# Kernel optimization log

Hardware: AMD Instinct MI355X
Metric: run time of the kernel (lower is better)

## Reference

```python
import math
import jax, jax.numpy as jnp
from jax import lax
import numpy as np


D_MODEL = 1024
BATCH = 16
SEQ = 2048
DEPTH = 1

D_MIX = D_MODEL
HEAD_DIM = 64
N_ATTN_HEADS = 8
N_KV_GROUPS = 2
HEADS_PER_GROUP = N_ATTN_HEADS // N_KV_GROUPS
D_ATTN = N_ATTN_HEADS * HEAD_DIM
D_KV = N_KV_GROUPS * HEAD_DIM
N_BRANCH = 3
D_CONV = D_MIX - D_ATTN
CONV_WIDTH = 3
CMP_BLOCK = 32
CMP_STRIDE = 16
CMP_HIDDEN = 256
SEL_BLOCK = 64
SEL_TOPK = 16
N_LOCAL_FORCED = 2
WINDOW = 512
Q_CHUNK = 32
N_BUCKETS = 32
MAX_DISTANCE = 128
D_FF = -(-(8 * D_MODEL // 3) // 256) * 256
D_IN_PROJ = D_ATTN + 6 * D_KV + N_BRANCH * N_ATTN_HEADS + 3 * D_CONV
EPS = 1e-6
NEG_INF = -1e30
FORCED_SCORE = 1e6


def rms_norm(x, gain):
    x32 = x.astype(jnp.float32)
    y = x32 * lax.rsqrt(jnp.mean(x32 * x32, axis=-1, keepdims=True) + EPS)
    return y.astype(x.dtype) * gain


def t5_bucket(rel):
    n = jnp.maximum(rel, 0)
    max_exact = N_BUCKETS // 2
    nf = jnp.maximum(n, 1).astype(jnp.float32)
    large = max_exact + (jnp.log(nf / max_exact) / math.log(MAX_DISTANCE / max_exact)
                         * (N_BUCKETS - max_exact)).astype(jnp.int32)
    return jnp.where(n < max_exact, n, jnp.minimum(large, N_BUCKETS - 1))


def head_bias(table, rel):
    b = table[t5_bucket(rel)]
    return jnp.moveaxis(b, -1, 0).reshape((N_KV_GROUPS, HEADS_PER_GROUP) + tuple(rel.shape))


def masked_softmax(logits, mask):
    logits = jnp.where(mask, logits.astype(jnp.float32), NEG_INF)
    p = jax.nn.softmax(logits, axis=-1)
    return p * jnp.any(mask, axis=-1, keepdims=True)


def nsa_mixer(q, k_c, v_c, k_s, v_s, k_w, v_w, gate_logits, q_gain, k_cmp_gain, k_sel_gain,
              k_win_gain, cmp_pos_k, cmp_pos_v, w_ck1, w_ck2, w_cv1, w_cv2, rel_bias_table):
    bsz, seq = q.shape[0], q.shape[1]
    G, HPG, DH = N_KV_GROUPS, HEADS_PER_GROUP, HEAD_DIM
    scale = DH ** -0.5
    t_pos = np.arange(seq)

    q = rms_norm(q.reshape(bsz, seq, G, HPG, DH), q_gain).transpose(0, 2, 3, 1, 4)

    def kv_heads(a):
        return a.reshape(bsz, seq, G, DH).transpose(0, 2, 1, 3)

    n_cmp = (seq - CMP_BLOCK) // CMP_STRIDE + 1
    cmp_start = np.arange(n_cmp) * CMP_STRIDE
    cmp_end = cmp_start + CMP_BLOCK - 1
    cmp_idx = cmp_start[:, None] + np.arange(CMP_BLOCK)[None, :]

    def compress(a, pos_emb, w1, w2):
        blocks = kv_heads(a)[:, :, cmp_idx] + pos_emb
        flat = blocks.reshape(bsz, G, n_cmp, CMP_BLOCK * DH)
        return jnp.dot(jax.nn.silu(jnp.dot(flat, w1)), w2)

    kc = rms_norm(compress(k_c, cmp_pos_k, w_ck1, w_ck2), k_cmp_gain)
    vc = compress(v_c, cmp_pos_v, w_cv1, w_cv2)
    rel_c = t_pos[:, None] - cmp_end[None, :]
    logits_c = jnp.einsum('bghsd,bgnd->bghsn', q, kc) * scale + head_bias(rel_bias_table, rel_c)
    p_c = masked_softmax(logits_c, jnp.asarray(rel_c >= 0))
    o_c = jnp.einsum('bghsn,bgnd->bghsd', p_c.astype(vc.dtype), vc)

    n_sel = seq // SEL_BLOCK
    top_k = min(SEL_TOPK, n_sel)
    sel_start = np.arange(n_sel) * SEL_BLOCK
    overlap = np.clip(np.minimum(cmp_end[:, None], sel_start[None, :] + SEL_BLOCK - 1)
                      - np.maximum(cmp_start[:, None], sel_start[None, :]) + 1, 0, None) / CMP_STRIDE
    p_slc = jnp.einsum('bghsn,nj->bgsj', p_c, jnp.asarray(overlap, jnp.float32))
    dist_blk = (t_pos // SEL_BLOCK)[:, None] - np.arange(n_sel)[None, :]
    valid = dist_blk >= 0
    forced = (np.arange(n_sel)[None, :] == 0) | (valid & (dist_blk < N_LOCAL_FORCED))
    score = jnp.where(valid, jnp.where(forced, FORCED_SCORE, p_slc), NEG_INF)
    sel_idx = lax.top_k(score, top_k)[1]

    k_blocks = rms_norm(kv_heads(k_s), k_sel_gain).reshape(bsz, G, n_sel, SEL_BLOCK, DH)
    v_blocks = kv_heads(v_s).reshape(bsz, G, n_sel, SEL_BLOCK, DH)
    tab_g = rel_bias_table.reshape(N_BUCKETS, G, HPG)
    b_ar = jnp.arange(bsz)[:, None, None, None]
    g_ar = jnp.arange(G)[None, :, None, None]
    n_tok = top_k * SEL_BLOCK

    pad = ((0, 0), (0, 0), (WINDOW, 0), (0, 0))
    kwin = jnp.pad(rms_norm(kv_heads(k_w), k_win_gain), pad)
    vwin = jnp.pad(kv_heads(v_w), pad)
    span = WINDOW + Q_CHUNK
    rel_w = WINDOW + np.arange(Q_CHUNK)[:, None] - np.arange(span)[None, :]
    bias_w = head_bias(rel_bias_table, rel_w)

    def chunk(ci):
        s0 = ci * Q_CHUNK
        t_q = s0 + jnp.arange(Q_CHUNK)
        qc = lax.dynamic_slice_in_dim(q, s0, Q_CHUNK, axis=3)
        idx = lax.dynamic_slice_in_dim(sel_idx, s0, Q_CHUNK, axis=2)
        kg = k_blocks[b_ar, g_ar, idx].reshape(bsz, G, Q_CHUNK, n_tok, DH)
        vg = v_blocks[b_ar, g_ar, idx].reshape(bsz, G, Q_CHUNK, n_tok, DH)
        key_pos = (idx[..., None] * SEL_BLOCK + jnp.arange(SEL_BLOCK)).reshape(bsz, G, Q_CHUNK, n_tok)
        rel_s = t_q[None, None, :, None] - key_pos
        bias_s = jnp.moveaxis(tab_g[t5_bucket(rel_s), g_ar], -1, 2)
        logits_s = jnp.einsum('bghqd,bgqkd->bghqk', qc, kg) * scale + bias_s
        p_s = masked_softmax(logits_s, (rel_s >= 0)[:, :, None])
        o_s = jnp.einsum('bghqk,bgqkd->bghqd', p_s.astype(vg.dtype), vg)
        kw = lax.dynamic_slice_in_dim(kwin, s0, span, axis=2)
        vw = lax.dynamic_slice_in_dim(vwin, s0, span, axis=2)
        key_pos_w = s0 - WINDOW + jnp.arange(span)
        rel = t_q[:, None] - key_pos_w[None, :]
        mask_w = (rel >= 0) & (rel < WINDOW) & (key_pos_w[None, :] >= 0)
        logits_w = jnp.einsum('bghqd,bgkd->bghqk', qc, kw) * scale + bias_w
        p_w = masked_softmax(logits_w, mask_w)
        o_w = jnp.einsum('bghqk,bgkd->bghqd', p_w.astype(vw.dtype), vw)
        return o_s, o_w

    o_s, o_w = lax.map(chunk, jnp.arange(seq // Q_CHUNK))

    def unchunk(o):
        return jnp.moveaxis(o, 0, 3).reshape(bsz, G, HPG, seq, DH)

    gates = jax.nn.sigmoid(gate_logits.reshape(bsz, seq, G, HPG, N_BRANCH)).transpose(0, 2, 3, 1, 4)
    o = gates[..., 0:1] * o_c + gates[..., 1:2] * unchunk(o_s) + gates[..., 2:3] * unchunk(o_w)
    return o.transpose(0, 3, 1, 2, 4).reshape(bsz, seq, D_ATTN)


def short_conv_mixer(b_gate, c_gate, xt, conv_w):
    seq = xt.shape[1]
    u = c_gate * xt
    u_pad = jnp.pad(u, ((0, 0), (CONV_WIDTH - 1, 0), (0, 0)))
    conv = sum(u_pad[:, k:k + seq] * conv_w[k] for k in range(CONV_WIDTH))
    return b_gate * conv


def swiglu(h, w1, w3, w2):
    return jnp.dot(jax.nn.silu(jnp.dot(h, w1)) * jnp.dot(h, w3), w2)


def setup_inputs(seed: int = 0) -> dict:
    key = jax.random.key(seed)
    ks = jax.random.split(key, 25)
    L = DEPTH

    def nrm(k, shape, s):
        return jax.random.normal(k, shape, jnp.float32) * s

    def gain(k, shape):
        return 1.0 + nrm(k, shape, 0.02)

    return {
        "x": nrm(ks[0], (BATCH, SEQ, D_MODEL), 1.0),
        "c": nrm(ks[1], (BATCH, D_MODEL), 1.0),
        "w_ada": nrm(ks[2], (L, D_MODEL, 6 * D_MODEL), 0.5 * D_MODEL ** -0.5),
        "b_ada": nrm(ks[3], (L, 6 * D_MODEL), 0.02),
        "norm1_gain": gain(ks[4], (L, D_MODEL)),
        "w_in": nrm(ks[5], (L, D_MODEL, D_IN_PROJ), D_MODEL ** -0.5),
        "q_gain": gain(ks[6], (L, HEAD_DIM)),
        "k_cmp_gain": gain(ks[7], (L, HEAD_DIM)),
        "k_sel_gain": gain(ks[8], (L, HEAD_DIM)),
        "k_win_gain": gain(ks[9], (L, HEAD_DIM)),
        "cmp_pos_k": nrm(ks[10], (L, CMP_BLOCK, HEAD_DIM), 0.1),
        "cmp_pos_v": nrm(ks[11], (L, CMP_BLOCK, HEAD_DIM), 0.1),
        "w_ck1": nrm(ks[12], (L, CMP_BLOCK * HEAD_DIM, CMP_HIDDEN), (CMP_BLOCK * HEAD_DIM) ** -0.5),
        "w_ck2": nrm(ks[13], (L, CMP_HIDDEN, HEAD_DIM), CMP_HIDDEN ** -0.5),
        "w_cv1": nrm(ks[14], (L, CMP_BLOCK * HEAD_DIM, CMP_HIDDEN), (CMP_BLOCK * HEAD_DIM) ** -0.5),
        "w_cv2": nrm(ks[15], (L, CMP_HIDDEN, HEAD_DIM), CMP_HIDDEN ** -0.5),
        "rel_bias_table": nrm(ks[16], (N_BUCKETS, N_ATTN_HEADS), 0.5),
        "conv_w": nrm(ks[17], (L, CONV_WIDTH, D_CONV), CONV_WIDTH ** -0.5),
        "attn_out_gain": gain(ks[18], (L, D_ATTN)),
        "conv_out_gain": gain(ks[19], (L, D_CONV)),
        "w_out": nrm(ks[20], (L, D_MIX, D_MODEL), D_MIX ** -0.5),
        "norm2_gain": gain(ks[21], (L, D_MODEL)),
        "w_ff1": nrm(ks[22], (L, D_MODEL, D_FF), D_MODEL ** -0.5),
        "w_ff3": nrm(ks[23], (L, D_MODEL, D_FF), D_MODEL ** -0.5),
        "w_ff2": nrm(ks[24], (L, D_FF, D_MODEL), D_FF ** -0.5),
    }


def reference(x, c, w_ada, b_ada, norm1_gain, w_in, q_gain, k_cmp_gain, k_sel_gain, k_win_gain,
              cmp_pos_k, cmp_pos_v, w_ck1, w_ck2, w_cv1, w_cv2, rel_bias_table, conv_w,
              attn_out_gain, conv_out_gain, w_out, norm2_gain, w_ff1, w_ff3, w_ff2):
    split_points = np.cumsum([D_ATTN] + [D_KV] * 6 + [N_BRANCH * N_ATTN_HEADS] + [D_CONV] * 3)[:-1].tolist()
    for layer in range(DEPTH):
        mod = jnp.dot(jax.nn.silu(c), w_ada[layer]) + b_ada[layer]
        shift1, scale1, gate1, shift2, scale2, gate2 = jnp.split(mod[:, None, :], 6, axis=-1)

        h = rms_norm(x, norm1_gain[layer]) * (1 + scale1) + shift1
        proj = jnp.dot(h, w_in[layer])
        q, k_c, v_c, k_s, v_s, k_w, v_w, gate_logits, b_gate, c_gate, xt = jnp.split(proj, split_points, axis=-1)
        y_attn = nsa_mixer(q, k_c, v_c, k_s, v_s, k_w, v_w, gate_logits, q_gain[layer],
                           k_cmp_gain[layer], k_sel_gain[layer], k_win_gain[layer],
                           cmp_pos_k[layer], cmp_pos_v[layer], w_ck1[layer], w_ck2[layer],
                           w_cv1[layer], w_cv2[layer], rel_bias_table)
        y_conv = short_conv_mixer(b_gate, c_gate, xt, conv_w[layer])
        y = jnp.concatenate([rms_norm(y_attn, attn_out_gain[layer]),
                             rms_norm(y_conv, conv_out_gain[layer])], axis=-1)
        x = x + gate1 * jnp.dot(y, w_out[layer])

        h2 = rms_norm(x, norm2_gain[layer]) * (1 + scale2) + shift2
        x = x + gate2 * swiglu(h2, w_ff1[layer], w_ff3[layer], w_ff2[layer])
    return x
```

## Files before the change

### kernel.hip

```cpp
#include <hip/hip_runtime.h>
#include <cstdio>
#include <cstdint>

constexpr int DM = 1024, NB = 16, SEQ = 2048, MTOK = NB * SEQ, HD = 64, NH = 8;
constexpr int NPROJ = 2840, DFF = 2816, NCMP = 127;
constexpr float EPSF = 1e-6f;

typedef _Float16 h16;
typedef _Float16 h16x4 __attribute__((ext_vector_type(4)));
typedef _Float16 h16x8 __attribute__((ext_vector_type(8)));
typedef __bf16 bf16x8_t __attribute__((ext_vector_type(8)));

constexpr size_t MiB = 1u << 20;
constexpr size_t WS_CTL = 0;
constexpr size_t WS_MOD = 1 * MiB;
constexpr size_t WS_BIAS13 = 1 * MiB + 512 * 1024;
constexpr size_t WS_SSQ2 = 2 * MiB;
constexpr size_t WS_KCNH = 4 * MiB;
constexpr size_t WS_KCNL = 4 * MiB + 512 * 1024;
constexpr size_t WS_VCC = 5 * MiB;
constexpr size_t WS_GATES = 6 * MiB;
constexpr size_t WS_A1H = 40 * MiB, WS_A1L = 104 * MiB;
constexpr size_t WS_QH = 168 * MiB, WS_QL = 200 * MiB;
constexpr size_t WS_KCH = 232 * MiB, WS_KCL = 240 * MiB, WS_VC = 248 * MiB, WS_KS = 256 * MiB, WS_VS = 264 * MiB, WS_KW = 272 * MiB, WS_VW = 280 * MiB;
constexpr size_t WS_BCX = 292 * MiB;
constexpr size_t WS_Y = 40 * MiB;
constexpr size_t WS_A2 = 232 * MiB;
constexpr size_t WS_U = 296 * MiB;
constexpr size_t WS_X1H = 168 * MiB;
constexpr size_t WS_END = 472 * MiB;

struct Params {
    const float *x, *c, *w_ada, *b_ada, *norm1_gain, *w_in, *q_gain, *k_cmp_gain, *k_sel_gain, *k_win_gain, *cmp_pos_k, *cmp_pos_v,
        *w_ck1, *w_ck2, *w_cv1, *w_cv2, *rel_bias, *conv_w, *attn_out_gain, *conv_out_gain, *w_out, *norm2_gain, *w_ff1, *w_ff3, *w_ff2;
    float* out;
    unsigned char* ws;
};

#define DEVI __device__ __forceinline__

DEVI float wsum(float v) {
#pragma unroll
    for (int o = 32; o > 0; o >>= 1) v += __shfl_xor(v, o);
    return v;
}
DEVI float wmax(float v) {
#pragma unroll
    for (int o = 32; o > 0; o >>= 1) v = fmaxf(v, __shfl_xor(v, o));
    return v;
}
DEVI float siluf(float v) { return v / (1.f + expf(-v)); }
DEVI float sigmf(float v) { return 1.f / (1.f + expf(-v)); }
DEVI float sigm_fast(float v) { return __builtin_amdgcn_rcpf(1.f + __builtin_amdgcn_exp2f(-1.4426950408889634f * v)); }
DEVI float silu_fast(float v) { return v * sigm_fast(v); }
DEVI int t5_bucket(int n) {
    if (n < 16) return n;
    int large = 16 + (int)(logf((float)n / 16.f) / 2.0794415416798357f * 16.f);
    return large < 31 ? large : 31;
}

namespace fg {
#define FG_LAS __attribute__((address_space(3)))
typedef float f32x4 __attribute__((ext_vector_type(4)));
typedef unsigned u32x4 __attribute__((ext_vector_type(4)));
typedef unsigned u32x2 __attribute__((ext_vector_type(2)));
constexpr int BM = 256, BK = 64, HALF = 128, HTB = HALF * BK * 2, STAGE_BYTES = 8 * HTB, NXCD = 8, WGM = 8;
__host__ __device__ __forceinline__ int lds_byte(int r, int c) { const int st = (r >> 4) * 2 + (c >> 5), rr = r & 15, cc = c & 31, ob = rr * 64 + cc * 2; return st * 1024 + (ob ^ (((ob >> 9) & 1) << 5)); }
__host__ __device__ __forceinline__ void stage_rc(int b, int& R, int& C) { const int st = b / 1024, sb = b % 1024, swz = sb ^ (((sb >> 9) & 1) << 5); R = (st >> 1) * 16 + swz / 64; C = (st & 1) * 32 + (swz % 64) / 2; }
__host__ __device__ __forceinline__ int perm32(int rho) { const int n = rho >> 4, i = rho & 15; return 8 * (i >> 2) + 4 * n + (i & 3); }
struct Unit { int pm, pn; };
struct Gemm {
    const h16* A; const h16* A2; const h16* Bt; int M, N, K, lda; size_t hstepA; int ldb;
    DEVI const char* a_tile(const Unit& u) const { return A2 ? (const char*)((u.pn & 1) ? A2 : A) + (size_t)u.pm * 2 * hstepA + (size_t)(u.pn >> 1) * K * 2 : (const char*)A + (size_t)u.pm * 2 * hstepA; }
    DEVI const char* b_tile(const Unit& u) const { return A2 ? (const char*)Bt + (size_t)(u.pn & 1) * 2 * HALF * ldb * 2 + (size_t)(u.pn >> 1) * K * 2 : (const char*)Bt + (size_t)u.pn * 2 * HALF * ldb * 2; }
};
struct StaticOrder {
    int nM, nN, nwg, G, c;
    __host__ __device__ void init(int M, int N, int G_, int c_) { nM = M / BM; nN = N / BM; nwg = nM * nN; G = G_; c = c_; }
    __host__ __device__ bool next(int i, Unit& u) const {
        const long L = (long)i * G + c; if (L >= nwg) return false;
        int wgid = (int)L; { const int q = nwg / NXCD, r = nwg % NXCD, xcd = wgid % NXCD, off = wgid / NXCD; wgid = (xcd < r ? xcd * (q + 1) : r * (q + 1) + (xcd - r) * q) + off; }
        const int nig = WGM * nN, gid = wgid / nig, fm = gid * WGM, gsz = (nM - fm) < WGM ? (nM - fm) : WGM;
        u.pm = fm + ((wgid % nig) % gsz); u.pn = (wgid % nig) / gsz; return true;
    }
};
#ifndef FG_ALIGN
#define FG_ALIGN true
#endif
#ifndef FG_SP2
#define FG_SP2 true
#endif
template <class Epi, bool ALIGN_EPI = FG_ALIGN, bool SP2 = FG_SP2>
DEVI void gemm_phase(FG_LAS unsigned char* lds, const Gemm g, const StaticOrder& S, const Epi& E) {
    const int tid = threadIdx.x, wid = __builtin_amdgcn_readfirstlane(tid >> 6), lane = tid & 63, wr = wid >> 2, wc = wid & 3, fr = lane & 15, fq = lane >> 4;
    const int K = g.K, nt = K / BK;
    unsigned voffA[2], voffB[2];
#pragma unroll
    for (int i = 0; i < 2; ++i) { int R, C; stage_rc(tid * 16 + i * 8192, R, C); const int Rb = Epi::PERM ? ((R & ~31) + perm32(R & 31)) : R;
        voffA[i] = (unsigned)(R * g.lda + C) * 2u; voffB[i] = (unsigned)(Rb * g.ldb + C) * 2u; }
    const size_t kstep = (size_t)(BK * 2);
    const size_t hstepA = g.hstepA, hstepB = (size_t)HALF * g.ldb * 2;
    const unsigned ldsw = (unsigned)wid * 1024u;
    const int aoff = lds_byte(wr * 64 + fr, fq * 8), boff = lds_byte(wc * 32 + fr, fq * 8);
#define FG_SA(b, h) (((b) * 2 + (h)) * HTB)
#define FG_SB(b, h) ((4 + (b) * 2 + (h)) * HTB)
#define FG_STAGE(bufoff, gbase, voff) do { _Pragma("unroll") for (int _i = 0; _i < 2; ++_i) \
        __builtin_amdgcn_global_load_lds((const unsigned*)((const char*)(gbase) + (voff)[_i]), (FG_LAS unsigned*)(lds + (bufoff) + ldsw + _i * 8192), 16, 0, 0); } while (0)
#define FG_LDA(dst, b, h) do { _Pragma("unroll") for (int m = 0; m < 4; ++m) _Pragma("unroll") for (int k = 0; k < 2; ++k) dst[m][k] = *(const FG_LAS h16x8*)(lds + FG_SA(b, h) + aoff + m * 2048 + k * 1024); } while (0)
#define FG_LDB(dst, b, h) do { _Pragma("unroll") for (int n = 0; n < 2; ++n) _Pragma("unroll") for (int k = 0; k < 2; ++k) dst[n][k] = *(const FG_LAS h16x8*)(lds + FG_SB(b, h) + boff + n * 2048 + k * 1024); } while (0)
#define FG_MMA(ai, bj, At, Bt) do { __builtin_amdgcn_s_setprio(1); _Pragma("unroll") for (int m = 0; m < 4; ++m) _Pragma("unroll") for (int n = 0; n < 2; ++n) _Pragma("unroll") for (int k = 0; k < 2; ++k) \
        acc[ai][bj][m][n] = __builtin_amdgcn_mfma_f32_16x16x32_f16(Bt[n][k], At[m][k], acc[ai][bj][m][n], 0, 0, 0); __builtin_amdgcn_s_setprio(0); } while (0)
#define FG_WAIT_V(n) asm volatile("s_waitcnt vmcnt(" #n ")" ::: "memory")
#define FG_WAIT_L(n) asm volatile("s_waitcnt lgkmcnt(" #n ")" ::: "memory")
#define FG_BAR __builtin_amdgcn_s_barrier()
#define FG_SCHED __builtin_amdgcn_sched_barrier(0)
    Unit cur, nxt; int ui = 0;
    if (!S.next(0, cur)) return;
    f32x4 acc[2][2][4][2];
#pragma unroll
    for (int a = 0; a < 2; ++a)
#pragma unroll
        for (int b = 0; b < 2; ++b)
#pragma unroll
            for (int m = 0; m < 4; ++m)
#pragma unroll
                for (int n = 0; n < 2; ++n) acc[a][b][m][n] = (f32x4){0.f, 0.f, 0.f, 0.f};
    h16x8 At[4][2], B0[2][2], B1[2][2];
    const char* cA = g.a_tile(cur); const char* cB = g.b_tile(cur);
    if constexpr (SP2) {
        FG_STAGE(FG_SB(0, 0), cB, voffB); FG_STAGE(FG_SB(0, 1), cB + hstepB, voffB); FG_STAGE(FG_SA(0, 0), cA, voffA); FG_STAGE(FG_SA(0, 1), cA + hstepA, voffA);
        if (wr == 1) FG_BAR;
        FG_WAIT_V(2); FG_BAR;
        FG_STAGE(FG_SB(1, 0), cB + kstep, voffB); FG_STAGE(FG_SA(1, 0), cA + kstep, voffA); FG_STAGE(FG_SB(1, 1), cB + hstepB + kstep, voffB);
        FG_WAIT_V(6); FG_BAR;
    } else {
        FG_STAGE(FG_SB(0, 0), cB, voffB); FG_STAGE(FG_SA(0, 0), cA, voffA); FG_STAGE(FG_SB(0, 1), cB + hstepB, voffB); FG_STAGE(FG_SA(0, 1), cA + hstepA, voffA);
        if (wr == 1) FG_BAR;
        FG_WAIT_V(4); FG_BAR;
        FG_STAGE(FG_SB(1, 0), cB + kstep, voffB); FG_STAGE(FG_SA(1, 0), cA + kstep, voffA); FG_STAGE(FG_SB(1, 1), cB + hstepB + kstep, voffB);
        FG_WAIT_V(6); FG_BAR;
    }
    for (;;) {
        const bool has_next = S.next(ui + 1, nxt);
        const char* nA = has_next ? g.a_tile(nxt) : cA; const char* nB = has_next ? g.b_tile(nxt) : cB;
        for (int t = 0; t < nt; t += 2) {
            const bool last = (t == nt - 2);
            const char* a1 = cA + (size_t)(t + 1) * kstep;
            const char* a2 = last ? nA : cA + (size_t)(t + 2) * kstep; const char* b2 = last ? nB : cB + (size_t)(t + 2) * kstep;
            const char* a3 = a2 + kstep; const char* b3 = b2 + kstep;
            if constexpr (SP2) {
            FG_LDB(B0, 0, 0); FG_LDB(B1, 0, 1); FG_SCHED; FG_LDA(At, 0, 0); FG_STAGE(FG_SA(1, 1), a1 + hstepA, voffA);
            FG_WAIT_V(8); FG_WAIT_L(0); FG_BAR; FG_MMA(0, 0, At, B0); FG_MMA(0, 1, At, B1); FG_BAR; FG_SCHED;
            FG_LDA(At, 0, 1); FG_STAGE(FG_SB(0, 0), b2, voffB); FG_STAGE(FG_SB(0, 1), b2 + hstepB, voffB); FG_STAGE(FG_SA(0, 0), a2, voffA);
            FG_WAIT_V(8); FG_WAIT_L(0); FG_BAR; FG_MMA(1, 0, At, B0); FG_MMA(1, 1, At, B1); FG_BAR; FG_SCHED;
            FG_LDB(B0, 1, 0); FG_LDB(B1, 1, 1); FG_SCHED; FG_LDA(At, 1, 0); FG_STAGE(FG_SA(0, 1), a2 + hstepA, voffA);
            FG_WAIT_V(8); FG_WAIT_L(0); FG_BAR; FG_MMA(0, 0, At, B0); FG_MMA(0, 1, At, B1); FG_BAR; FG_SCHED;
            FG_LDA(At, 1, 1); FG_STAGE(FG_SB(1, 0), b3, voffB); FG_STAGE(FG_SB(1, 1), b3 + hstepB, voffB); FG_STAGE(FG_SA(1, 0), a3, voffA);
            FG_WAIT_V(8); FG_WAIT_L(0); FG_BAR; FG_MMA(1, 0, At, B0); FG_MMA(1, 1, At, B1); FG_BAR; FG_SCHED;
            } else {
            FG_LDB(B0, 0, 0); FG_SCHED; FG_LDA(At, 0, 0); FG_STAGE(FG_SA(1, 1), a1 + hstepA, voffA);
            FG_WAIT_L(8); FG_BAR; FG_WAIT_L(0); FG_MMA(0, 0, At, B0); FG_BAR; FG_SCHED;
            FG_LDB(B1, 0, 1); FG_STAGE(FG_SB(0, 0), b2, voffB);
            FG_BAR; FG_WAIT_L(0); FG_MMA(0, 1, At, B1); FG_BAR;
            FG_LDA(At, 0, 1); FG_STAGE(FG_SA(0, 0), a2, voffA);
            FG_BAR; FG_WAIT_L(0); FG_MMA(1, 0, At, B0); FG_BAR; FG_SCHED;
            FG_STAGE(FG_SB(0, 1), b2 + hstepB, voffB);
            FG_WAIT_V(6); FG_BAR; FG_MMA(1, 1, At, B1); FG_BAR;
            FG_LDB(B0, 1, 0); FG_SCHED; FG_LDA(At, 1, 0); FG_STAGE(FG_SA(0, 1), a2 + hstepA, voffA);
            FG_WAIT_L(8); FG_BAR; FG_WAIT_L(0); FG_MMA(0, 0, At, B0); FG_BAR; FG_SCHED;
            FG_LDB(B1, 1, 1); FG_STAGE(FG_SB(1, 0), b3, voffB);
            FG_BAR; FG_WAIT_L(0); FG_MMA(0, 1, At, B1); FG_BAR;
            FG_LDA(At, 1, 1); FG_STAGE(FG_SA(1, 0), a3, voffA);
            FG_BAR; FG_WAIT_L(0); FG_MMA(1, 0, At, B0); FG_BAR; FG_SCHED;
            FG_STAGE(FG_SB(1, 1), b3 + hstepB, voffB);
            FG_WAIT_V(6); FG_BAR; FG_MMA(1, 1, At, B1); FG_BAR;
            }
        }
        if constexpr (ALIGN_EPI) { if (wr == 0) FG_BAR; }
        E(acc, cur, wr, wc, fr, fq);
        if (!has_next) break;
#pragma unroll
        for (int a = 0; a < 2; ++a)
#pragma unroll
            for (int b = 0; b < 2; ++b)
#pragma unroll
                for (int m = 0; m < 4; ++m)
#pragma unroll
                    for (int n = 0; n < 2; ++n) acc[a][b][m][n] = (f32x4){0.f, 0.f, 0.f, 0.f};
        cur = nxt; cA = nA; cB = nB; ++ui;
        if constexpr (ALIGN_EPI) { if (wr == 1) FG_BAR; }
    }
    FG_WAIT_V(0);
    if constexpr (!ALIGN_EPI) { if (wr == 0) FG_BAR; }
    FG_BAR;
#undef FG_SA
#undef FG_SB
#undef FG_STAGE
#undef FG_LDA
#undef FG_LDB
#undef FG_MMA
#undef FG_WAIT_V
#undef FG_WAIT_L
#undef FG_BAR
#undef FG_SCHED
}
}

constexpr size_t WS_WIN = 10 * MiB;
constexpr size_t WS_WOUT = 16 * MiB;
constexpr size_t WS_W13 = 18 * MiB;
constexpr size_t WS_W2 = 29 * MiB;
constexpr size_t WS_WC1 = 35 * MiB;
constexpr size_t WS_POSB = 9 * MiB;
constexpr size_t WS_HID = 104 * MiB;

DEVI int inproj_src(int nrow) {
    const int pn = nrow >> 8, tc = nrow & 255;
    if (pn < 5) { const int gi = 4 * pn + ((tc & 127) >> 5), d = 32 * (tc >> 7) + (tc & 31); return 64 * gi + d; }
    if (pn < 11) return 1304 + 256 * (pn - 5) + tc;
    return tc < 24 ? 1280 + tc : -1;
}
template <class SRC>
DEVI void transpose_item(const SRC& src, int K, h16* WT, float* scr, int item, int nblk, int lane) {
    const int kb = item / nblk, nb = item % nblk, k0 = 64 * kb, n0 = 32 * nb;
    float tv[32];
#pragma unroll
    for (int i = 0; i < 32; ++i) tv[i] = src(k0 + 2 * i + (lane >> 5), n0 + (lane & 31));
#pragma unroll
    for (int i = 0; i < 32; ++i) scr[(2 * i + (lane >> 5)) * 33 + (lane & 31)] = tv[i];
    asm volatile("s_waitcnt lgkmcnt(0)" ::: "memory");
    const int c = lane & 7;
#pragma unroll
    for (int j = 0; j < 4; ++j) { const int n = (lane >> 3) + 8 * j; const float* s = scr + (8 * c) * 33 + n;
        h16x8 o;
#pragma unroll
        for (int q = 0; q < 8; ++q) o[q] = (h16)s[q * 33];
        *(h16x8*)(WT + (size_t)(n0 + n) * K + k0 + 8 * c) = o; }
    asm volatile("s_waitcnt lgkmcnt(0)" ::: "memory");
}
struct SrcWin { const float* W; DEVI float operator()(int k, int n) const { const int s = inproj_src(n); return s < 0 ? 0.f : W[(size_t)k * NPROJ + s]; } };
struct SrcWout { const float *W, *ga, *gc; DEVI float operator()(int k, int n) const { return W[(size_t)k * 1024 + n] * (k < 512 ? ga[k] : gc[k - 512]); } };
struct SrcW13 { const float *W1, *W3; DEVI float operator()(int k, int n) const { const int pn = n >> 8, tc = n & 255; return tc < 128 ? W1[(size_t)k * DFF + 128 * pn + tc] : W3[(size_t)k * DFF + 128 * pn + tc - 128]; } };
struct SrcW2 { const float* W; DEVI float operator()(int k, int n) const { return W[(size_t)k * 1024 + n]; } };
struct SrcWc1 { const float *Wk, *Wv; DEVI float operator()(int k, int n) const { return n < 256 ? Wk[(size_t)k * 256 + n] : Wv[(size_t)k * 256 + n - 256]; } };
struct EF_ffn2 {
    static constexpr bool PERM = true;
    const Params* P;
    DEVI void operator()(const fg::f32x4 (&acc)[2][2][4][2], const fg::Unit& u, int wr, int wc, int fr, int fq) const {
        const Params& p = *P;
        const float* mod = (const float*)(p.ws + WS_MOD);
        const h16* X1 = (const h16*)(p.ws + WS_X1H);
        const int b = (u.pm * 256) >> 11;
#pragma unroll
        for (int bj = 0; bj < 2; ++bj) {
            const int col = u.pn * 256 + 128 * bj + 32 * wc + 8 * fq;
            h16x8 xv[2][4];
#pragma unroll
            for (int ai = 0; ai < 2; ++ai)
#pragma unroll
                for (int m = 0; m < 4; ++m) xv[ai][m] = *(const h16x8*)(X1 + (size_t)(u.pm * 256 + 128 * ai + 64 * wr + 16 * m + fr) * 1024 + col);
            fg::f32x4 g2[2];
#pragma unroll
            for (int n = 0; n < 2; ++n) g2[n] = *(const fg::f32x4*)(mod + b * 6144 + 5120 + col + 4 * n);
#pragma unroll
            for (int ai = 0; ai < 2; ++ai)
#pragma unroll
                for (int m = 0; m < 4; ++m) {
                    float* op = p.out + (size_t)(u.pm * 256 + 128 * ai + 64 * wr + 16 * m + fr) * 1024 + col;
#pragma unroll
                    for (int n = 0; n < 2; ++n) {
                        fg::f32x4 o;
#pragma unroll
                        for (int i = 0; i < 4; ++i) o[i] = (float)xv[ai][m][4 * n + i] + g2[n][i] * acc[ai][bj][m][n][i];
                        *(fg::f32x4*)(op + 4 * n) = o;
                    }
                }
        }
    }
};
DEVI void ph_ffn2_fast(const Params& P, unsigned char* lds_raw) {
    fg::Gemm g{(const h16*)(P.ws + WS_U), nullptr, (const h16*)(P.ws + WS_W2), MTOK, 1024, DFF, DFF, (size_t)128 * DFF * 2, DFF};
    fg::StaticOrder S; S.init(MTOK, 1024, gridDim.x, blockIdx.x);
    EF_ffn2 E{&P};
    fg::gemm_phase<EF_ffn2>((FG_LAS unsigned char*)lds_raw, g, S, E);
}

struct EF_ffn1 {
    static constexpr bool PERM = true;
    const Params* P;
    DEVI void operator()(const fg::f32x4 (&acc)[2][2][4][2], const fg::Unit& u, int wr, int wc, int fr, int fq) const {
        const Params& p = *P;
        const float* bias13 = (const float*)(p.ws + WS_BIAS13);
        const float* SSQ = (const float*)(p.ws + WS_SSQ2);
        h16* U = (h16*)(p.ws + WS_U);
        const int b = (u.pm * 256) >> 11, col = 128 * u.pn + 32 * wc + 8 * fq;
        fg::f32x4 sq[2][4];
#pragma unroll
        for (int ai = 0; ai < 2; ++ai)
#pragma unroll
            for (int m = 0; m < 4; ++m) sq[ai][m] = *(const fg::f32x4*)(SSQ + (size_t)(u.pm * 256 + 128 * ai + 64 * wr + 16 * m + fr) * 16 + 4 * fq);
        fg::f32x4 b1[2], b3[2];
#pragma unroll
        for (int n = 0; n < 2; ++n) { b1[n] = *(const fg::f32x4*)(bias13 + b * 5632 + col + 4 * n); b3[n] = *(const fg::f32x4*)(bias13 + b * 5632 + 2816 + col + 4 * n); }
        float rstd[2][4];
#pragma unroll
        for (int ai = 0; ai < 2; ++ai)
#pragma unroll
            for (int m = 0; m < 4; ++m) {
                float s = (sq[ai][m][0] + sq[ai][m][1]) + (sq[ai][m][2] + sq[ai][m][3]);
                s += __shfl_xor(s, 16); s += __shfl_xor(s, 32);
                rstd[ai][m] = rsqrtf(s * (1.f / 1024.f) + EPSF);
            }
#pragma unroll
        for (int ai = 0; ai < 2; ++ai)
#pragma unroll
            for (int m = 0; m < 4; ++m) {
                const int row = u.pm * 256 + 128 * ai + 64 * wr + 16 * m + fr;
                h16x8 o;
#pragma unroll
                for (int n = 0; n < 2; ++n)
#pragma unroll
                    for (int i = 0; i < 4; ++i) {
                        const float a = rstd[ai][m] * acc[ai][0][m][n][i] + b1[n][i];
                        const float c = rstd[ai][m] * acc[ai][1][m][n][i] + b3[n][i];
                        o[4 * n + i] = (h16)(silu_fast(a) * c);
                    }
                *(h16x8*)(U + (size_t)row * DFF + col) = o;
            }
    }
};
DEVI void ph_ffn1_fast(const Params& P, unsigned char* lds_raw) {
    fg::Gemm g{(const h16*)(P.ws + WS_A2), nullptr, (const h16*)(P.ws + WS_W13), MTOK, 5632, 1024, 1024, (size_t)128 * 1024 * 2, 1024};
    fg::StaticOrder S; S.init(MTOK, 5632, gridDim.x, blockIdx.x);
    EF_ffn1 E{&P};
    fg::gemm_phase<EF_ffn1>((FG_LAS unsigned char*)lds_raw, g, S, E);
}

struct EF_outproj {
    static constexpr bool PERM = true;
    const Params* P;
    DEVI void operator()(const fg::f32x4 (&acc)[2][2][4][2], const fg::Unit& u, int wr, int wc, int fr, int fq) const {
        const Params& p = *P;
        const float* mod = (const float*)(p.ws + WS_MOD);
        h16* A2 = (h16*)(p.ws + WS_A2);
        h16* X1 = (h16*)(p.ws + WS_X1H);
        float* SSQ = (float*)(p.ws + WS_SSQ2);
        const int b = (u.pm * 256) >> 11;
        float ss[2][4];
#pragma unroll
        for (int ai = 0; ai < 2; ++ai)
#pragma unroll
            for (int m = 0; m < 4; ++m) ss[ai][m] = 0.f;
#pragma unroll
        for (int bj = 0; bj < 2; ++bj) {
            const int col = u.pn * 256 + 128 * bj + 32 * wc + 8 * fq;
            fg::f32x4 g1[2], gs[2];
#pragma unroll
            for (int n = 0; n < 2; ++n) {
                g1[n] = *(const fg::f32x4*)(mod + b * 6144 + 2048 + col + 4 * n);
                const fg::f32x4 s2 = *(const fg::f32x4*)(mod + b * 6144 + 4096 + col + 4 * n), n2 = *(const fg::f32x4*)(p.norm2_gain + col + 4 * n);
                gs[n] = n2 * (s2 + 1.f);
            }
#pragma unroll
            for (int ai = 0; ai < 2; ++ai) {
                fg::f32x4 xv[4][2];
#pragma unroll
                for (int m = 0; m < 4; ++m) { const float* xp = p.x + (size_t)(u.pm * 256 + 128 * ai + 64 * wr + 16 * m + fr) * 1024 + col; xv[m][0] = *(const fg::f32x4*)xp; xv[m][1] = *(const fg::f32x4*)(xp + 4); }
#pragma unroll
                for (int m = 0; m < 4; ++m) {
                    const int row = u.pm * 256 + 128 * ai + 64 * wr + 16 * m + fr;
                    h16x8 xh, ah;
#pragma unroll
                    for (int n = 0; n < 2; ++n) {
                        const fg::f32x4 x1 = xv[m][n] + g1[n] * acc[ai][bj][m][n];
                        const fg::f32x4 a = x1 * gs[n];
#pragma unroll
                        for (int i = 0; i < 4; ++i) { xh[4 * n + i] = (h16)x1[i]; ah[4 * n + i] = (h16)a[i]; }
                        ss[ai][m] += (x1[0] * x1[0] + x1[1] * x1[1]) + (x1[2] * x1[2] + x1[3] * x1[3]);
                    }
                    *(h16x8*)(X1 + (size_t)row * 1024 + col) = xh;
                    *(h16x8*)(A2 + (size_t)row * 1024 + col) = ah;
                }
            }
        }
#pragma unroll
        for (int ai = 0; ai < 2; ++ai)
#pragma unroll
            for (int m = 0; m < 4; ++m) {
                float s = ss[ai][m];
                s += __shfl_xor(s, 16); s += __shfl_xor(s, 32);
                if (fq == 0) SSQ[(size_t)(u.pm * 256 + 128 * ai + 64 * wr + 16 * m + fr) * 16 + u.pn * 4 + wc] = s;
            }
    }
};
DEVI void ph_outproj_fast(const Params& P, unsigned char* lds_raw) {
    fg::Gemm g{(const h16*)(P.ws + WS_Y), nullptr, (const h16*)(P.ws + WS_WOUT), MTOK, 1024, 1024, 1024, (size_t)128 * 1024 * 2, 1024};
    fg::StaticOrder S; S.init(MTOK, 1024, gridDim.x, blockIdx.x);
    EF_outproj E{&P};
    fg::gemm_phase<EF_outproj>((FG_LAS unsigned char*)lds_raw, g, S, E);
}

struct EF_inproj {
    static constexpr bool PERM = true;
    const Params* P;
    DEVI void operator()(const fg::f32x4 (&acc)[2][2][4][2], const fg::Unit& u, int wr, int wc, int fr, int fq) const {
        const Params& p = *P;
        const int pn = u.pn;
        if (pn < 5) {
            const int gi = 4 * pn + wc;
            const int kind = gi < 8 ? 0 : 1 + ((gi - 8) >> 1), g = gi & 1;
            const bool normed = (kind == 0 || kind == 3 || kind == 5);
            const float qsc = kind == 0 ? 0.125f * 1.4426950408889634f : 1.f;
            const float* gn = kind == 0 ? p.q_gain : kind == 3 ? p.k_sel_gain : p.k_win_gain;
            fg::f32x4 gv[2][2];
#pragma unroll
            for (int bj = 0; bj < 2; ++bj)
#pragma unroll
                for (int n = 0; n < 2; ++n) gv[bj][n] = normed ? *(const fg::f32x4*)(gn + 32 * bj + 8 * fq + 4 * n) : (fg::f32x4){1.f, 1.f, 1.f, 1.f};
            h16* base = (h16*)(p.ws + (kind == 0 ? WS_QH : kind == 1 ? WS_KCH : kind == 2 ? WS_VC : kind == 3 ? WS_KS : kind == 4 ? WS_VS : kind == 5 ? WS_KW : WS_VW));
#pragma unroll
            for (int ai = 0; ai < 2; ++ai)
#pragma unroll
                for (int m = 0; m < 4; ++m) {
                    const int row = u.pm * 256 + 128 * ai + 64 * wr + 16 * m + fr;
                    float ss = 0.f;
#pragma unroll
                    for (int bj = 0; bj < 2; ++bj)
#pragma unroll
                        for (int n = 0; n < 2; ++n) { const fg::f32x4 v = acc[ai][bj][m][n]; ss += (v[0] * v[0] + v[1] * v[1]) + (v[2] * v[2] + v[3] * v[3]); }
                    ss += __shfl_xor(ss, 16); ss += __shfl_xor(ss, 32);
                    const float rstd = normed ? rsqrtf(ss * (1.f / 64.f) + EPSF) : 1.f;
                    h16* dst = kind == 0 ? base + (size_t)row * 512 + gi * 64 : base + ((size_t)((row >> 11) * 2 + g) * 2048 + (row & 2047)) * 64;
#pragma unroll
                    for (int bj = 0; bj < 2; ++bj) {
                        h16x8 o;
                        if (kind == 4 || kind == 6) {
                            bf16x8_t ob;
#pragma unroll
                            for (int n = 0; n < 2; ++n)
#pragma unroll
                                for (int i = 0; i < 4; ++i) ob[4 * n + i] = (__bf16)acc[ai][bj][m][n][i];
                            o = __builtin_bit_cast(h16x8, ob);
                        } else {
#pragma unroll
                            for (int n = 0; n < 2; ++n)
#pragma unroll
                                for (int i = 0; i < 4; ++i) o[4 * n + i] = (h16)(acc[ai][bj][m][n][i] * (rstd * qsc) * gv[bj][n][i]);
                        }
                        *(h16x8*)(dst + 32 * bj + 8 * fq) = o;
                    }
                }
        } else if (pn < 11) {
            h16* BCX = (h16*)(p.ws + WS_BCX);
#pragma unroll
            for (int ai = 0; ai < 2; ++ai)
#pragma unroll
                for (int m = 0; m < 4; ++m) {
                    const int row = u.pm * 256 + 128 * ai + 64 * wr + 16 * m + fr;
#pragma unroll
                    for (int bj = 0; bj < 2; ++bj) {
                        h16x8 o;
#pragma unroll
                        for (int n = 0; n < 2; ++n)
#pragma unroll
                            for (int i = 0; i < 4; ++i) o[4 * n + i] = (h16)acc[ai][bj][m][n][i];
                        *(h16x8*)(BCX + (size_t)row * 1536 + 256 * (pn - 5) + 128 * bj + 32 * wc + 8 * fq) = o;
                    }
                }
        } else {
            if (wc == 0 && fq < 3) {
                float* GA = (float*)(p.ws + WS_GATES);
#pragma unroll
                for (int ai = 0; ai < 2; ++ai)
#pragma unroll
                    for (int m = 0; m < 4; ++m) {
                        const int row = u.pm * 256 + 128 * ai + 64 * wr + 16 * m + fr;
#pragma unroll
                        for (int n = 0; n < 2; ++n) *(fg::f32x4*)(GA + (size_t)row * 24 + 8 * fq + 4 * n) = acc[ai][0][m][n];
                    }
            }
        }
    }
};
DEVI void ph_inproj_fast(const Params& P, unsigned char* lds_raw) {
    fg::Gemm g{(const h16*)(P.ws + WS_A1H), nullptr, (const h16*)(P.ws + WS_WIN), MTOK, 3072, 1024, 1024, (size_t)128 * 1024 * 2, 1024};
    fg::StaticOrder S; S.init(MTOK, 3072, gridDim.x, blockIdx.x);
    EF_inproj E{&P};
    fg::gemm_phase<EF_inproj>((FG_LAS unsigned char*)lds_raw, g, S, E);
}

constexpr size_t WS_SH2H = 140 * MiB;
constexpr size_t WS_HIDP = 104 * MiB;
struct EF_compress {
    static constexpr bool PERM = false;
    const Params* P;
    DEVI void operator()(const fg::f32x4 (&acc)[2][2][4][2], const fg::Unit& u, int wr, int wc, int fr, int fq) const {
        const Params& p = *P;
        float* HID = (float*)(p.ws + WS_HIDP) + (size_t)(u.pn >> 1) * 4096 * 512 + 256 * (u.pn & 1);
#pragma unroll
        for (int bj = 0; bj < 2; ++bj)
#pragma unroll
            for (int n = 0; n < 2; ++n) {
                const int col = 128 * bj + 32 * wc + 16 * n + 4 * fq;
#pragma unroll
                for (int ai = 0; ai < 2; ++ai)
#pragma unroll
                    for (int m = 0; m < 4; ++m) {
                        const int row = u.pm * 256 + 128 * ai + 64 * wr + 16 * m + fr;
                        *(fg::f32x4*)(HID + (size_t)row * 512 + col) = acc[ai][bj][m][n];
                    }
            }
    }
};
DEVI void ph_compress_fast(const Params& P, unsigned char* lds_raw) {
    fg::Gemm g{(const h16*)(P.ws + WS_KCH), (const h16*)(P.ws + WS_VC), (const h16*)(P.ws + WS_WC1), 4096, 2048, 512, 1024, (size_t)2048 * 64 * 2, 2048};
    fg::StaticOrder S; S.init(4096, 2048, gridDim.x, blockIdx.x);
    EF_compress E{&P};
    fg::gemm_phase<EF_compress>((FG_LAS unsigned char*)lds_raw, g, S, E);
}
struct EF_bias13 {
    static constexpr bool PERM = true;
    const Params* P;
    DEVI void operator()(const fg::f32x4 (&acc)[2][2][4][2], const fg::Unit& u, int wr, int wc, int fr, int fq) const {
        if (wr != 0) return;
        float* bias13 = (float*)(P->ws + WS_BIAS13) + fr * 5632 + 128 * u.pn + 32 * wc + 8 * fq;
#pragma unroll
        for (int n = 0; n < 2; ++n) { *(fg::f32x4*)(bias13 + 4 * n) = acc[0][0][0][n]; *(fg::f32x4*)(bias13 + 2816 + 4 * n) = acc[0][1][0][n]; }
    }
};
DEVI void ph_bias13_gemm(const Params& P, unsigned char* lds_raw) {
    fg::Gemm g{(const h16*)(P.ws + WS_SH2H), nullptr, (const h16*)(P.ws + WS_W13), 256, 5632, 1024, 1024, (size_t)128 * 1024 * 2, 1024};
    fg::StaticOrder S; S.init(256, 5632, 22, (int)blockIdx.x - 128);
    EF_bias13 E{&P};
    fg::gemm_phase<EF_bias13>((FG_LAS unsigned char*)lds_raw, g, S, E);
}
constexpr size_t WS_MODP = 144 * MiB;
constexpr size_t WS_POSBP = 9 * MiB + 64 * 1024;
DEVI void fma16(float (&acc)[16], const float* s, float w) {
    const float4 s0 = *(const float4*)(s), s1 = *(const float4*)(s + 4), s2 = *(const float4*)(s + 8), s3 = *(const float4*)(s + 12);
    acc[0] += s0.x * w; acc[1] += s0.y * w; acc[2] += s0.z * w; acc[3] += s0.w * w; acc[4] += s1.x * w; acc[5] += s1.y * w; acc[6] += s1.z * w; acc[7] += s1.w * w;
    acc[8] += s2.x * w; acc[9] += s2.y * w; acc[10] += s2.z * w; acc[11] += s2.w * w; acc[12] += s3.x * w; acc[13] += s3.y * w; acc[14] += s3.z * w; acc[15] += s3.w * w;
}
DEVI void ph_prep2(const Params& P, float* lds) {
    const int tid = threadIdx.x, blk = blockIdx.x;
    const int lane = tid & 63, wv = tid >> 6;
    if (gridDim.x == 256 ? blk < 192 : true) {
        for (int task = blk; task < 192; task += (gridDim.x == 256 ? 192 : gridDim.x)) {
            const int ks = task & 15, jc = task >> 4;
            float* sT = lds;
            __syncthreads();
            for (int i = tid; i < 1024; i += 512) { const int kk = i >> 4, b = i & 15; sT[i] = siluf(P.c[b * 1024 + ks * 64 + kk]); }
            __syncthreads();
            const int j = jc * 512 + tid;
            float acc[16];
#pragma unroll
            for (int b = 0; b < 16; ++b) acc[b] = 0.f;
            const float* w = P.w_ada + (size_t)(ks * 64) * 6144 + j;
#pragma unroll 1
            for (int k0 = 0; k0 < 64; k0 += 32) {
                float wv32[32];
#pragma unroll
                for (int kk = 0; kk < 32; ++kk) wv32[kk] = w[(size_t)(k0 + kk) * 6144];
#pragma unroll
                for (int kk = 0; kk < 32; ++kk) { fma16(acc, sT + (k0 + kk) * 16, wv32[kk]); if ((kk & 3) == 3) __builtin_amdgcn_sched_barrier(0); }
            }
            float* modp = (float*)(P.ws + WS_MODP);
#pragma unroll
            for (int b = 0; b < 16; ++b) modp[(size_t)(ks * 16 + b) * 6144 + j] = acc[b];
        }
        __syncthreads();
    }
    if (gridDim.x == 256 ? blk >= 192 : true) {
        for (int ks = (gridDim.x == 256 ? blk - 192 : blk); ks < 64; ks += (gridDim.x == 256 ? 64 : gridDim.x)) {
            const int which = tid >> 8, j = tid & 255;
            const float* w1 = (which ? P.w_cv1 : P.w_ck1) + (size_t)(ks * 32) * 256 + j;
            const float* pos = (which ? P.cmp_pos_v : P.cmp_pos_k) + ks * 32;
            float wv32[32], acc = 0.f;
#pragma unroll
            for (int kk = 0; kk < 32; ++kk) wv32[kk] = w1[(size_t)kk * 256];
#pragma unroll
            for (int kk = 0; kk < 32; ++kk) acc += pos[kk] * wv32[kk];
            ((float*)(P.ws + WS_POSBP))[ks * 512 + tid] = acc;
        }
    }
    float* scr = lds + wv * 4096;
    constexpr int I_IN = 16 * 96, I_OUT = 16 * 32, I_13 = 16 * 176, I_2 = 44 * 32, I_C = 32 * 16, NIT = I_IN + I_OUT + I_13 + I_2 + I_C;
    int it0, its, ite;
    if (gridDim.x == 256) { if (blk < 192) { it0 = blk * 8 + wv; its = 1536; ite = 4608; } else { it0 = 4608 + (blk - 192) * 8 + wv; its = 512; ite = NIT; } }
    else { it0 = blk * 8 + wv; its = gridDim.x * 8; ite = NIT; }
    for (int it = it0; it < ite; it += its) {
        int r = it;
        if (r < I_IN) { transpose_item(SrcWin{P.w_in}, 1024, (h16*)(P.ws + WS_WIN), scr, r, 96, lane); continue; } r -= I_IN;
        if (r < I_OUT) { transpose_item(SrcWout{P.w_out, P.attn_out_gain, P.conv_out_gain}, 1024, (h16*)(P.ws + WS_WOUT), scr, r, 32, lane); continue; } r -= I_OUT;
        if (r < I_13) { transpose_item(SrcW13{P.w_ff1, P.w_ff3}, 1024, (h16*)(P.ws + WS_W13), scr, r, 176, lane); continue; } r -= I_13;
        if (r < I_2) { transpose_item(SrcW2{P.w_ff2}, DFF, (h16*)(P.ws + WS_W2), scr, r, 32, lane); continue; } r -= I_2;
        transpose_item(SrcWc1{P.w_ck1, P.w_cv1}, 2048, (h16*)(P.ws + WS_WC1), scr, r, 16, lane);
    }
}
DEVI void ph_norm1_2(const Params& P, float* lds) {
    const int tid = threadIdx.x, lane = tid & 63, wv = tid >> 6, blk = blockIdx.x;
    const float* modp = (const float*)(P.ws + WS_MODP);
    float* mod = (float*)(P.ws + WS_MOD);
    h16* A1H = (h16*)(P.ws + WS_A1H);
    for (int rg = blk; rg < 256; rg += gridDim.x) {
        const int b = rg >> 4, sl = rg & 15;
        float* ms = lds;
        {
            float v4[4];
#pragma unroll
            for (int q = 0; q < 4; ++q) v4[q] = P.b_ada[tid + 512 * q];
#pragma unroll
            for (int ks = 0; ks < 16; ++ks)
#pragma unroll
                for (int q = 0; q < 4; ++q) v4[q] += modp[(size_t)(ks * 16 + b) * 6144 + tid + 512 * q];
#pragma unroll
            for (int q = 0; q < 4; ++q) ms[tid + 512 * q] = v4[q];
        }
        if (tid < 384) { const int j = sl * 384 + tid; float v = P.b_ada[j];
#pragma unroll
            for (int ks = 0; ks < 16; ++ks) v += modp[(size_t)(ks * 16 + b) * 6144 + j];
            mod[b * 6144 + j] = v;
            if (j >= 3072 && j < 4096) ((h16*)(P.ws + WS_SH2H))[b * 1024 + j - 3072] = (h16)v; }
        __syncthreads();
        for (int r = wv * 16; r < wv * 16 + 16; r += 8) {
            float4 v[8][4];
#pragma unroll
            for (int rr = 0; rr < 8; ++rr) { const float* xr = P.x + (size_t)(rg * 128 + r + rr) * 1024;
#pragma unroll
                for (int j = 0; j < 4; ++j) { const fg::f32x4 t = __builtin_nontemporal_load((const fg::f32x4*)(xr + 256 * j + 4 * lane)); v[rr][j] = make_float4(t[0], t[1], t[2], t[3]); } }
#pragma unroll
            for (int rr = 0; rr < 8; ++rr) {
                const int row = rg * 128 + r + rr;
                float s = 0.f;
#pragma unroll
                for (int j = 0; j < 4; ++j) s += v[rr][j].x * v[rr][j].x + v[rr][j].y * v[rr][j].y + v[rr][j].z * v[rr][j].z + v[rr][j].w * v[rr][j].w;
                const float rstd = rsqrtf(wsum(s) * (1.f / 1024.f) + EPSF);
#pragma unroll
                for (int j = 0; j < 4; ++j) {
                    const int k = 256 * j + 4 * lane;
                    const float4 g = *(const float4*)(P.norm1_gain + k);
                    const float4 sh = *(const float4*)(ms + k);
                    const float4 sc = *(const float4*)(ms + 1024 + k);
                    h16x4 hi;
                    hi[0] = (h16)(v[rr][j].x * rstd * g.x * (1.f + sc.x) + sh.x);
                    hi[1] = (h16)(v[rr][j].y * rstd * g.y * (1.f + sc.y) + sh.y);
                    hi[2] = (h16)(v[rr][j].z * rstd * g.z * (1.f + sc.z) + sh.z);
                    hi[3] = (h16)(v[rr][j].w * rstd * g.w * (1.f + sc.w) + sh.w);
                    *(h16x4*)(A1H + (size_t)row * 1024 + k) = hi;
                }
            }
        }
        __syncthreads();
    }
    if (blk == 88) {
        const float* pp = (const float*)(P.ws + WS_POSBP);
        float v = 0.f;
#pragma unroll
        for (int ks = 0; ks < 64; ++ks) v += pp[ks * 512 + tid];
        ((float*)(P.ws + WS_POSB))[tid] = v;
    }
}
constexpr int CW_CONVQ = 64;
DEVI void ph_conv2(const Params& P, float* lds) {
    const int lane = threadIdx.x & 63, wv = threadIdx.x >> 6;
    const h16* BCX = (const h16*)(P.ws + WS_BCX);
    h16* Y = (h16*)(P.ws + WS_Y);
    unsigned* ticket = (unsigned*)(P.ws + WS_CTL) + CW_CONVQ;
    volatile unsigned* slot = (volatile unsigned*)lds;
    const int c = lane * 8;
    float cw[3][8];
#pragma unroll
    for (int k = 0; k < 3; ++k)
#pragma unroll
        for (int i = 0; i < 8; ++i) cw[k][i] = P.conv_w[k * 512 + c + i];
    for (;;) {
        __syncthreads();
        if (threadIdx.x == 0) slot[0] = __hip_atomic_fetch_add(ticket, 1u, __ATOMIC_RELAXED, __HIP_MEMORY_SCOPE_AGENT);
        __syncthreads();
        const unsigned chunk = slot[0];
        if (chunk >= MTOK / 64) break;
        const int rowb = chunk * 64 + wv * 8, tb = rowb & 2047;
        const h16* rb = BCX + (size_t)rowb * 1536;
        float um1[8], um2[8];
        {
            h16x8 ca = {}, xa = {}, cb = {}, xb = {};
            if (tb >= 1) { ca = *(const h16x8*)(rb - 1536 + 512 + c); xa = *(const h16x8*)(rb - 1536 + 1024 + c); }
            if (tb >= 2) { cb = *(const h16x8*)(rb - 3072 + 512 + c); xb = *(const h16x8*)(rb - 3072 + 1024 + c); }
#pragma unroll
            for (int i = 0; i < 8; ++i) { um1[i] = (float)ca[i] * (float)xa[i]; um2[i] = (float)cb[i] * (float)xb[i]; }
        }
#pragma unroll
        for (int half = 0; half < 2; ++half) {
            h16x8 bgv[4], cv[4], xv[4];
#pragma unroll
            for (int j = 0; j < 4; ++j) { const h16* r2 = rb + (size_t)(half * 4 + j) * 1536; bgv[j] = *(const h16x8*)(r2 + c); cv[j] = *(const h16x8*)(r2 + 512 + c); xv[j] = *(const h16x8*)(r2 + 1024 + c); }
#pragma unroll
            for (int j = 0; j < 4; ++j) {
                float y[8], ssq = 0.f;
#pragma unroll
                for (int i = 0; i < 8; ++i) {
                    const float u0 = (float)cv[j][i] * (float)xv[j][i];
                    y[i] = (float)bgv[j][i] * (um2[i] * cw[0][i] + um1[i] * cw[1][i] + u0 * cw[2][i]);
                    um2[i] = um1[i]; um1[i] = u0;
                    ssq += y[i] * y[i];
                }
                const float rstd = rsqrtf(wsum(ssq) * (1.f / 512.f) + EPSF);
                h16x8 o;
#pragma unroll
                for (int i = 0; i < 8; ++i) o[i] = (h16)(y[i] * rstd);
                *(h16x8*)(Y + (size_t)(rowb + half * 4 + j) * 1024 + 512 + c) = o;
            }
        }
    }
}
DEVI void ph_compress2b(const Params& P, float* lds) {
    const int tid = threadIdx.x, lane = tid & 63, wv = tid >> 6;
    const int which = blockIdx.x & 1, nbw = (gridDim.x + 1 - which) >> 1, bw = blockIdx.x >> 1;
    const float* w2 = which ? P.w_cv2 : P.w_ck2;
    for (int i = tid; i < 4096; i += 512) *(float4*)(lds + 4 * i) = *(const float4*)(w2 + 4 * i);
    __syncthreads();
    const float* HID = (const float*)(P.ws + WS_HIDP);
    const float* posb = (const float*)(P.ws + WS_POSB);
    h16* dst = (h16*)(P.ws + (which ? WS_VCC : WS_KCNH));
    const float gain = P.k_cmp_gain[lane];
    for (int r = bw * 8 + wv; r < 4096; r += nbw * 8) {
        float o = 0.f;
        if ((r & 127) < 127) {
            float4 h4 = *(const float4*)(posb + 256 * which + 4 * lane);
#pragma unroll
            for (int ks = 0; ks < 4; ++ks) { const float4 t = *(const float4*)(HID + (size_t)ks * 4096 * 512 + (size_t)r * 512 + 256 * which + 4 * lane); h4.x += t.x; h4.y += t.y; h4.z += t.z; h4.w += t.w; }
            h4.x = silu_fast(h4.x); h4.y = silu_fast(h4.y); h4.z = silu_fast(h4.z); h4.w = silu_fast(h4.w);
#pragma unroll
            for (int jj = 0; jj < 64; ++jj) {
                o += __builtin_bit_cast(float, __builtin_amdgcn_readlane(__builtin_bit_cast(int, h4.x), jj)) * lds[(4 * jj + 0) * 64 + lane];
                o += __builtin_bit_cast(float, __builtin_amdgcn_readlane(__builtin_bit_cast(int, h4.y), jj)) * lds[(4 * jj + 1) * 64 + lane];
                o += __builtin_bit_cast(float, __builtin_amdgcn_readlane(__builtin_bit_cast(int, h4.z), jj)) * lds[(4 * jj + 2) * 64 + lane];
                o += __builtin_bit_cast(float, __builtin_amdgcn_readlane(__builtin_bit_cast(int, h4.w), jj)) * lds[(4 * jj + 3) * 64 + lane];
            }
            if (which == 0) o = o * rsqrtf(wsum(o * o) * (1.f / 64.f) + EPSF) * gain;
        }
        if (which) { const __bf16 ob = (__bf16)o; dst[(size_t)r * 64 + lane] = __builtin_bit_cast(h16, ob); } else dst[(size_t)r * 64 + lane] = (h16)o;
    }
}

namespace fa {
#define FA_LAS __attribute__((address_space(3)))
typedef float f32x16 __attribute__((ext_vector_type(16)));
typedef short s16x4 __attribute__((ext_vector_type(4)));
typedef short s16x8 __attribute__((ext_vector_type(8)));
constexpr float LOG2E = 1.4426950408889634f, NEGBIG = -30000.f, THR = 8.f;
constexpr int STAGE_B = 32768, L_BIAS = 65536, L_OT = 69632  , L_SLAB = 69632,
              L_SELM = 135168, L_SSQ = 135424, L_CB = 141568, OST_PITCH = 1040;

struct TileSrc { const h16 *k0, *k1, *v0, *v1; };
struct WaveCtx { int hi; int koff[4]; int voff; int dk, dv; FA_LAS const float* brow; };
DEVI void tile_dma(const TileSrc& S, int key0, FA_LAS unsigned char* st, const WaveCtx& W, int wv) {
    const size_t ko = (size_t)key0 * 64 + W.dk, vo = (size_t)key0 * 64 + W.dv;
    __builtin_amdgcn_global_load_lds((const unsigned*)(S.k0 + ko), (FA_LAS unsigned*)(st + wv * 1024), 16, 0, 0);
    __builtin_amdgcn_global_load_lds((const unsigned*)(S.k1 + ko), (FA_LAS unsigned*)(st + 8192 + wv * 1024), 16, 0, 0);
    __builtin_amdgcn_global_load_lds((const unsigned*)(S.v0 + vo), (FA_LAS unsigned*)(st + 16384 + wv * 1024), 16, 0, 0);
    __builtin_amdgcn_global_load_lds((const unsigned*)(S.v1 + vo), (FA_LAS unsigned*)(st + 24576 + wv * 1024), 16, 0, 0);
}
DEVI float max3f(float a, float b, float c) { float r; asm("v_max3_f32 %0, %1, %2, %3" : "=v"(r) : "v"(a), "v"(b), "v"(c)); return r; }

template <bool LOOKUP, bool EMASK, int RELMUL, int PSB>
DEVI void tile_step(FA_LAS const unsigned char* Kt, FA_LAS const unsigned char* Vt, const WaveCtx& W, const h16x8 (&qf)[4], f32x16 (&O)[2], float& mhat, float& lsum,
                    float cinit, int relb, int klo, int khi, f32x16& pA, f32x16& pB) {
    f32x16 p0, p1;
    {
        h16x8 kf[8];
#pragma unroll
        for (int s = 0; s < 4; ++s) { kf[2 * s] = *(FA_LAS const h16x8*)(Kt + W.koff[s]); kf[2 * s + 1] = *(FA_LAS const h16x8*)(Kt + 4096 + W.koff[s]); }
#pragma unroll
        for (int r = 0; r < 16; ++r) { p0[r] = cinit; p1[r] = cinit; }
        __builtin_amdgcn_sched_barrier(0);
        __builtin_amdgcn_s_setprio(1);
        p0 = __builtin_amdgcn_mfma_f32_32x32x16_f16(kf[0], qf[0], p0, 0, 0, 0);
        p1 = __builtin_amdgcn_mfma_f32_32x32x16_f16(kf[1], qf[0], p1, 0, 0, 0);
#pragma unroll
        for (int s = 1; s < 4; ++s) {
            p0 = __builtin_amdgcn_mfma_f32_32x32x16_f16(kf[2 * s], qf[s], p0, 0, 0, 0);
            p1 = __builtin_amdgcn_mfma_f32_32x32x16_f16(kf[2 * s + 1], qf[s], p1, 0, 0, 0);
        }
        __builtin_amdgcn_s_setprio(0);
    }
    const unsigned vb = (unsigned)(uintptr_t)Vt + (unsigned)W.voff;
    s16x4 vlo[8], vhi[8];
#pragma unroll
    for (int i = 0; i < 8; ++i) {
        asm volatile("ds_read_b64_tr_b16 %0, %1 offset:%c2" : "=&v"(vlo[i]) : "v"(vb), "i"((i >> 2) * 4096 + ((i >> 1) & 1) * 2048 + (i & 1) * 256) : "memory");
        asm volatile("ds_read_b64_tr_b16 %0, %1 offset:%c2" : "=&v"(vhi[i]) : "v"(vb), "i"((i >> 2) * 4096 + ((i >> 1) & 1) * 2048 + (i & 1) * 256 + 1024) : "memory");
    }
    if (LOOKUP) {
        const int relh = relb - RELMUL * 4 * W.hi;
#pragma unroll
        for (int r = 0; r < 16; ++r) {
            const int kc = (r & 3) + 8 * (r >> 2);
            int i0 = relh - RELMUL * kc;
            i0 = i0 < 0 ? 0 : (i0 > 127 ? 127 : i0);
            p0[r] += W.brow[i0];
        }
        __builtin_amdgcn_sched_barrier(0);
#pragma unroll
        for (int r = 0; r < 16; ++r) {
            const int kc = (r & 3) + 8 * (r >> 2);
            int i1 = relh - RELMUL * (kc + 32);
            i1 = i1 < 0 ? 0 : (i1 > 127 ? 127 : i1);
            p1[r] += W.brow[i1];
        }
    }
    if (EMASK) {
        const int kl = klo - 4 * W.hi, kh = khi - 4 * W.hi;
#pragma unroll
        for (int r = 0; r < 16; ++r) {
            const int kc = (r & 3) + 8 * (r >> 2);
            p0[r] = (kc >= kl && kc <= kh) ? p0[r] : NEGBIG;
            p1[r] = (kc + 32 >= kl && kc + 32 <= kh) ? p1[r] : NEGBIG;
        }
    }
    float sacc = 0.f, sacc1 = 0.f;
#pragma unroll
    for (int r = 0; r < 16; ++r) { p0[r] = __builtin_amdgcn_exp2f(p0[r]); p1[r] = __builtin_amdgcn_exp2f(p1[r]); sacc += p0[r]; asm("" : "+v"(sacc)); sacc1 += p1[r]; asm("" : "+v"(sacc1)); }
    lsum += sacc + sacc1;
    if (PSB >= 0) {
#pragma unroll
        for (int g4 = 0; g4 < 4; ++g4) {
            pA[PSB + g4] += 2.f * (p0[4 * g4] + p0[4 * g4 + 1] + p0[4 * g4 + 2]) + p0[4 * g4 + 3]; pB[PSB + g4] += p0[4 * g4 + 3];
            pA[PSB + 4 + g4] += 2.f * (p1[4 * g4] + p1[4 * g4 + 1] + p1[4 * g4 + 2]) + p1[4 * g4 + 3]; pB[PSB + 4 + g4] += p1[4 * g4 + 3];
        }
    }
    bf16x8_t pk[4];
#pragma unroll
    for (int kk = 0; kk < 4; ++kk)
#pragma unroll
        for (int j = 0; j < 8; ++j) pk[kk][j] = (__bf16)((kk >> 1) ? p1[8 * (kk & 1) + j] : p0[8 * (kk & 1) + j]);
    asm volatile("s_waitcnt lgkmcnt(0)" : "+v"(vlo[0]), "+v"(vhi[0]), "+v"(vlo[1]), "+v"(vhi[1]), "+v"(vlo[2]), "+v"(vhi[2]), "+v"(vlo[3]), "+v"(vhi[3]),
                 "+v"(vlo[4]), "+v"(vhi[4]), "+v"(vlo[5]), "+v"(vhi[5]), "+v"(vlo[6]), "+v"(vhi[6]), "+v"(vlo[7]), "+v"(vhi[7]) :: "memory");
    __builtin_amdgcn_sched_barrier(0);
    __builtin_amdgcn_s_setprio(1);
#pragma unroll
    for (int i = 0; i < 8; ++i) {
        const s16x8 v8 = {vlo[i][0], vlo[i][1], vlo[i][2], vlo[i][3], vhi[i][0], vhi[i][1], vhi[i][2], vhi[i][3]};
        O[i & 1] = __builtin_amdgcn_mfma_f32_32x32x16_bf16(__builtin_bit_cast(bf16x8_t, v8), pk[i >> 1], O[i & 1], 0, 0, 0);
    }
    __builtin_amdgcn_s_setprio(0);
}

DEVI unsigned wave_or(unsigned v) {
#pragma unroll
    for (int o = 1; o < 64; o <<= 1) v |= (unsigned)__shfl_xor((int)v, o);
    return v;
}

template <int MODE>
DEVI void branch_loop(unsigned tmask, const TileSrc& S, FA_LAS unsigned char* lds, const WaveCtx& W, const h16x8 (&qf)[4], f32x16 (&O)[2], float& mhat, float& lsum,
                      int g, int wv, int tq, int bt, int jlo, unsigned lmask, unsigned gunion) {
    f32x16 dA, dB;
    int jb = __builtin_ctz(tmask); tmask &= tmask - 1;
    tile_dma(S, 64 * jb, lds, W, wv);
    __syncthreads();
    int cur = 0;
    const float b31 = W.brow[127];
#pragma unroll 1
    for (;;) {
        const int nj = tmask ? __builtin_ctz(tmask) : -1;
        if (nj >= 0) { tmask &= tmask - 1; tile_dma(S, 64 * nj, lds + (cur ^ 1) * STAGE_B, W, wv); }
        FA_LAS const unsigned char* st = lds + cur * STAGE_B;
        FA_LAS const unsigned char* Kt = st + g * 8192;
        FA_LAS const unsigned char* Vt = st + 16384 + g * 8192;
        const bool lookup = (jb + 2 >= bt);
        const int relb = tq - 64 * jb;
        if (MODE == 1) {
            if ((gunion >> jb) & 1u) {
                const bool sel = (lmask >> jb) & 1u;
                if (jb == bt) tile_step<true, true, 1, -1>(Kt, Vt, W, qf, O, mhat, lsum, sel ? -mhat : NEGBIG, relb, -1000, relb, dA, dB);
                else if (lookup) tile_step<true, false, 1, -1>(Kt, Vt, W, qf, O, mhat, lsum, sel ? -mhat : NEGBIG, relb, 0, 0, dA, dB);
                else tile_step<false, false, 1, -1>(Kt, Vt, W, qf, O, mhat, lsum, sel ? b31 - mhat : NEGBIG, relb, 0, 0, dA, dB);
            }
        } else {
            const bool emask = (jb == bt) || (jb == jlo);
            if (lookup) {
                if (emask) tile_step<true, true, 1, -1>(Kt, Vt, W, qf, O, mhat, lsum, -mhat, relb, relb - 511, relb, dA, dB);
                else tile_step<true, false, 1, -1>(Kt, Vt, W, qf, O, mhat, lsum, -mhat, relb, 0, 0, dA, dB);
            } else {
                if (emask) tile_step<false, true, 1, -1>(Kt, Vt, W, qf, O, mhat, lsum, b31 - mhat, relb, relb - 511, relb, dA, dB);
                else tile_step<false, false, 1, -1>(Kt, Vt, W, qf, O, mhat, lsum, b31 - mhat, relb, 0, 0, dA, dB);
            }
        }
        __syncthreads();
        if (nj < 0) break;
        jb = nj; cur ^= 1;
    }
}

DEVI void attn_unit(const Params& P, FA_LAS unsigned char* lds, int b, int qt) {
    const int tid = threadIdx.x, lane = tid & 63, wv = __builtin_amdgcn_readfirstlane(tid >> 6), hi = lane >> 5, q = lane & 31, g = wv >> 2;
    const int q0 = 32 * qt, bt = q0 >> 6, tq = q0 + q, row0 = b * 2048 + q0;
    WaveCtx W; W.hi = hi;
    { const int x = (q >> 1) & 7;
#pragma unroll
      for (int s = 0; s < 4; ++s) W.koff[s] = q * 128 + (((2 * s + hi) ^ x) * 16); }
    W.voff = hi * 512 + ((lane >> 4) & 1) * 128 + ((lane & 15) >> 2) * 32 + (lane & 3) * 8;
    W.dk = (8 * wv + (lane >> 3)) * 64 + (((lane & 7) ^ ((4 * wv + (lane >> 4)) & 7)) * 8);
    W.dv = (8 * wv + 4 * (lane >> 5) + ((lane & 7) >> 1)) * 64 + ((lane >> 3) & 3) * 16 + (lane & 1) * 8;
    W.brow = (FA_LAS const float*)(lds + L_BIAS) + wv * 128;
    FA_LAS float* OtL = (FA_LAS float*)(lds + L_OT) + wv * 2048 + lane;
    const h16* QH = (const h16*)(P.ws + WS_QH);
    h16x8 qf[4];
#pragma unroll
    for (int s = 0; s < 4; ++s) qf[s] = *(const h16x8*)(QH + (size_t)(row0 + q) * 512 + wv * 64 + 16 * s + 8 * hi);
    FA_LAS float* gts = (FA_LAS float*)(lds + L_SSQ + 1024) + wv * 96;
    if (hi == 0) { const float* gl = (const float*)(P.ws + WS_GATES) + (size_t)(row0 + q) * 24 + wv * 3; gts[q] = sigm_fast(gl[0]); gts[32 + q] = sigm_fast(gl[1]); gts[64 + q] = sigm_fast(gl[2]); }
    unsigned lmask = (2u << bt) - 1u, gunion = lmask, uall = lmask;
    {
        const size_t cb = (size_t)b * 2 * 128 * 64;
        TileSrc S{(const h16*)(P.ws + WS_KCNH) + cb, (const h16*)(P.ws + WS_KCNH) + cb + 128 * 64, (const h16*)(P.ws + WS_VCC) + cb, (const h16*)(P.ws + WS_VCC) + cb + 128 * 64};
        const bool two = (q0 >> 4) >= 64;
        tile_dma(S, 0, lds, W, wv);
        if (two) tile_dma(S, 64, lds + STAGE_B, W, wv);
        __syncthreads();
        f32x16 O[2], pA, pB;
#pragma unroll
        for (int r = 0; r < 16; ++r) { O[0][r] = 0.f; O[1][r] = 0.f; pA[r] = 0.f; pB[r] = 0.f; }
        float mhat = ((FA_LAS const float*)(lds + L_CB))[wv], lsum = 0.f;
        const int nq = tq >= 31 ? (tq - 31) >> 4 : -1;
        tile_step<true, true, 16, 0>(lds + g * 8192, lds + 16384 + g * 8192, W, qf, O, mhat, lsum, -mhat, tq - 31, -1000, nq, pA, pB);
        if (two) tile_step<true, true, 16, 8>(lds + STAGE_B + g * 8192, lds + STAGE_B + 16384 + g * 8192, W, qf, O, mhat, lsum, -mhat, tq - 31 - 1024, -1000, nq - 64, pA, pB);
        const float lt = lsum + __shfl_xor(lsum, 32);
        const float inv = lt > 0.f ? 1.f / lt : 0.f;
        const float sc = gts[q] * inv;
#pragma unroll
        for (int r = 0; r < 16; ++r) { O[0][r] *= sc; O[1][r] *= sc; }
        if (bt >= 16) {
            FA_LAS float* slab = (FA_LAS float*)(lds + L_SLAB) + (wv * 32 + q) * 32;
#pragma unroll
            for (int i = 0; i < 16; ++i) {
                const float a = pA[i] * inv, bv = pB[i] * inv;
                const float rc = __shfl_xor(bv, 32);
                float rp = 0.f;
                if (i > 0) rp = __shfl_xor(pB[i - 1] * inv, 32);
                slab[2 * i + hi] = a + (hi ? rc : rp);
            }
        }
        __syncthreads();
        if (bt >= 16) {
            FA_LAS const float* slabs = (FA_LAS const float*)(lds + L_SLAB);
            FA_LAS unsigned* selm = (FA_LAS unsigned*)(lds + L_SELM);
            int lane2 = threadIdx.x & 63; asm volatile("" : "+v"(lane2));
            const int j = lane2 & 31;
#pragma unroll 1
            for (int it = 0; it < 4; ++it) {
                const int rr = 8 * wv + 2 * it + (lane2 >> 5), gg = rr >> 5, qq = rr & 31;
                float sc2 = 0.f;
#pragma unroll
                for (int hh = 0; hh < 4; ++hh) sc2 += slabs[((gg * 4 + hh) * 32 + qq) * 32 + j];
                FA_LAS float* srow = (FA_LAS float*)(lds + 139520) + wv * 64 + (lane2 & 32);
                srow[j] = sc2;
                int rank = 0;
#pragma unroll
                for (int i4 = 0; i4 < 8; ++i4) {
                    const fg::f32x4 s4 = *(FA_LAS const fg::f32x4*)(srow + 4 * i4);
                    const float sv[4] = {s4[0], s4[1], s4[2], s4[3]};
#pragma unroll
                    for (int e = 0; e < 4; ++e) { const int i = 4 * i4 + e; rank += (i >= 1 && i <= bt - 2 && (sv[e] > sc2 || (sv[e] == sc2 && i < j))) ? 1 : 0; }
                }
                const bool forced = (j == 0 || j == bt || j == bt - 1), cand = (j >= 1 && j <= bt - 2);
                const bool sel = forced || (cand && rank < 13);
                const unsigned long long m64 = __ballot(sel);
                if (lane2 == 0) { selm[8 * wv + 2 * it] = (unsigned)m64; selm[8 * wv + 2 * it + 1] = (unsigned)(m64 >> 32); }
            }
            __syncthreads();
            lmask = selm[g * 32 + (lane2 & 31)];
            gunion = wave_or(lmask);
            uall = wave_or(selm[lane2]);
            gunion = __builtin_amdgcn_readfirstlane(gunion); uall = __builtin_amdgcn_readfirstlane(uall);
        }
#pragma unroll
        for (int r = 0; r < 16; ++r) { OtL[r * 64] = O[0][r]; OtL[(16 + r) * 64] = O[1][r]; }
    }
    {
        const size_t kb = (size_t)b * 2 * 2048 * 64;
        TileSrc S{(const h16*)(P.ws + WS_KS) + kb, (const h16*)(P.ws + WS_KS) + kb + 2048 * 64, (const h16*)(P.ws + WS_VS) + kb, (const h16*)(P.ws + WS_VS) + kb + 2048 * 64};
        f32x16 O[2];
#pragma unroll
        for (int r = 0; r < 16; ++r) { O[0][r] = 0.f; O[1][r] = 0.f; }
        float mhat = ((FA_LAS const float*)(lds + L_CB))[8 + wv], lsum = 0.f;
        branch_loop<1>(uall, S, lds, W, qf, O, mhat, lsum, g, wv, tq, bt, 0, lmask, gunion);
        const float lt = lsum + __shfl_xor(lsum, 32);
        const float sc = gts[32 + q] / lt;
#pragma unroll
        for (int r = 0; r < 16; ++r) { OtL[r * 64] += sc * O[0][r]; OtL[(16 + r) * 64] += sc * O[1][r]; }
    }
    {
        const size_t kb = (size_t)b * 2 * 2048 * 64;
        TileSrc S{(const h16*)(P.ws + WS_KW) + kb, (const h16*)(P.ws + WS_KW) + kb + 2048 * 64, (const h16*)(P.ws + WS_VW) + kb, (const h16*)(P.ws + WS_VW) + kb + 2048 * 64};
        f32x16 O[2];
#pragma unroll
        for (int r = 0; r < 16; ++r) { O[0][r] = 0.f; O[1][r] = 0.f; }
        float mhat = ((FA_LAS const float*)(lds + L_CB))[16 + wv], lsum = 0.f;
        const int jlo = q0 >= 511 ? (q0 - 511) >> 6 : 0;
        const unsigned wmask = ((2u << bt) - 1u) & ~((1u << jlo) - 1u);
        branch_loop<2>(wmask, S, lds, W, qf, O, mhat, lsum, g, wv, tq, bt, q0 >= 511 ? jlo : -1, 0u, 0u);
        const float lt = lsum + __shfl_xor(lsum, 32);
        const float sc = gts[64 + q] / lt;
        float ss = 0.f;
#pragma unroll
        for (int r = 0; r < 16; ++r) { O[0][r] = OtL[r * 64] + sc * O[0][r]; O[1][r] = OtL[(16 + r) * 64] + sc * O[1][r]; ss += O[0][r] * O[0][r] + O[1][r] * O[1][r]; }
        ss += __shfl_xor(ss, 32);
        int tid2 = threadIdx.x; asm volatile("" : "+v"(tid2));
        const int q2 = tid2 & 31, hi2 = (tid2 >> 5) & 1;
        FA_LAS float* ssq = (FA_LAS float*)(lds + L_SSQ);
        if (hi2 == 0) ssq[wv * 32 + q2] = ss;
        __syncthreads();
        float tot = 0.f;
#pragma unroll
        for (int w = 0; w < 8; ++w) tot += ssq[w * 32 + q2];
        const float rstd = rsqrtf(tot * (1.f / 512.f) + EPSF);
#pragma unroll
        for (int db = 0; db < 2; ++db)
#pragma unroll
            for (int g4 = 0; g4 < 4; ++g4) {
                h16x4 o;
#pragma unroll
                for (int i = 0; i < 4; ++i) o[i] = (h16)(O[db][4 * g4 + i] * rstd);
                *(FA_LAS h16x4*)(lds + q2 * OST_PITCH + (wv * 64 + 32 * db + 8 * g4 + 4 * hi2) * 2) = o;
            }
        __syncthreads();
        h16* Y = (h16*)(P.ws + WS_Y);
#pragma unroll
        for (int i = 0; i < 4; ++i) {
            const int cid = tid2 + 512 * i, rw = cid >> 6, cc = cid & 63;
            const h16x8 v = *(FA_LAS const h16x8*)(lds + rw * OST_PITCH + cc * 16);
            *(h16x8*)(Y + (size_t)(row0 + rw) * 1024 + cc * 8) = v;
        }
        __syncthreads();
    }
}

DEVI void attn_phase(const Params& P, unsigned char* lds_raw) {
    FA_LAS unsigned char* lds = (FA_LAS unsigned char*)lds_raw;
    FA_LAS float* bias = (FA_LAS float*)(lds + L_BIAS);
    for (int i = threadIdx.x; i < 8 * 128; i += 512) { const int h = i >> 7, n = i & 127; bias[i] = P.rel_bias[t5_bucket(n) * 8 + h] * LOG2E; }
    if (threadIdx.x < 24) {
        const int br = threadIdx.x >> 3, h = threadIdx.x & 7;
        const float* kg = br == 0 ? P.k_cmp_gain : br == 1 ? P.k_sel_gain : P.k_win_gain;
        float gq = 0.f, gk = 0.f, tb = 0.f;
        for (int d = 0; d < 64; ++d) { gq = fmaxf(gq, fabsf(P.q_gain[d])); gk = fmaxf(gk, fabsf(kg[d])); }
        for (int n = 0; n < 32; ++n) tb = fmaxf(tb, fabsf(P.rel_bias[n * 8 + h]));
        ((FA_LAS float*)(lds + L_CB))[threadIdx.x] = LOG2E * (8.f * gq * gk + tb) + 0.5f;
    }
    __syncthreads();
    if (gridDim.x == 256) {
        const int x = blockIdx.x & 7, m = blockIdx.x >> 3;
#pragma unroll 1
        for (int i = 0; i < 4; ++i) attn_unit(P, lds, 2 * x + (i >> 1), (i & 1) ? m : 63 - m);
    } else {
#pragma unroll 1
        for (int u = blockIdx.x; u < 1024; u += gridDim.x) attn_unit(P, lds, u >> 6, u & 63);
    }
}
}

#define LAS __attribute__((address_space(3)))
#define XB_TMO      128
#define XB_XCNT(j)  (256  + 64 * (j))
#define XB_XSUB(j)  (1280 + 64 * (j))
#define XB_XGEN(j)  (2304 + 64 * (j))
#define XB_TOP      3328
#define XB_TOPGEN   3392
#define XCD_BAR_WORDS 3456
#define XB_SPIN_CAP (1u << 22)
__device__ __forceinline__ unsigned xb_ld(unsigned* p)              { return __hip_atomic_load(p, __ATOMIC_RELAXED, __HIP_MEMORY_SCOPE_AGENT); }
__device__ __forceinline__ unsigned xb_add(unsigned* p, unsigned v) { return __hip_atomic_fetch_add(p, v, __ATOMIC_RELAXED, __HIP_MEMORY_SCOPE_AGENT); }
__device__ __forceinline__ unsigned xb_xcc_id() { return (unsigned)__builtin_amdgcn_s_getreg((3 << 11) | 20) & 0xFu; }
#define XB_SPIN(cond, bar) do { unsigned _sp = 0; while (cond) { __builtin_amdgcn_s_sleep(1); \
    if ((++_sp & 255u) == 0u) { if (xb_ld(&(bar)[XB_TMO])) break; if (_sp > XB_SPIN_CAP) { atomicAdd(&(bar)[XB_TMO], 1u); break; } } } } while (0)
struct XcdBarrier { unsigned* bar; unsigned x; volatile LAS unsigned* st; };
__device__ __forceinline__ XcdBarrier xcd_barrier_post(unsigned* bar, volatile LAS unsigned* st) {
    XcdBarrier b; b.bar = bar; b.x = xb_xcc_id(); b.st = st;
    if (threadIdx.x == 0) (void)xb_add(&bar[XB_XCNT(b.x)], 1u);
    return b;
}
__device__ __forceinline__ void xcd_barrier_complete(unsigned* bar, unsigned x, unsigned& nloc, unsigned& nx) {
    const unsigned G = gridDim.x * gridDim.y * gridDim.z;
    unsigned sum, cnt, mine, sp = 0u;
    for (;;) {
        sum = 0u; cnt = 0u; mine = 0u;
#pragma unroll
        for (unsigned j = 0; j < 16; ++j) { const unsigned c = xb_ld(&bar[XB_XCNT(j)]); sum += c; cnt += (c > 0u) ? 1u : 0u; mine = (j == x) ? c : mine; }
        if (sum == G) break;
        __builtin_amdgcn_s_sleep(1);
        if ((++sp & 255u) == 0u) { if (xb_ld(&bar[XB_TMO])) break; if (sp > XB_SPIN_CAP) { atomicAdd(&bar[XB_TMO], 1u); break; } }
    }
    nloc = mine > 0u ? mine : 1u; nx = cnt > 0u ? cnt : 1u;
}
__device__ __forceinline__ void xcd_barrier(const XcdBarrier& b) {
    asm volatile("s_waitcnt vmcnt(0)" ::: "memory");
    __syncthreads();
    if (threadIdx.x == 0) {
        unsigned* bar = b.bar;
        __builtin_amdgcn_s_waitcnt(0);
        unsigned nloc = b.st[0], nx = b.st[1];
        if (nloc == 0u) { xcd_barrier_complete(bar, b.x, nloc, nx); b.st[0] = nloc; b.st[1] = nx; }
        const unsigned old = xb_add(&bar[XB_XSUB(b.x)], 1u);
        const unsigned gen = old / nloc;
        if (old + 1u == (gen + 1u) * nloc) {
            __builtin_amdgcn_fence(__ATOMIC_RELEASE, "agent");
            asm volatile("s_waitcnt vmcnt(0)" ::: "memory");
            const unsigned og = xb_add(&bar[XB_TOP], 1u);
            const unsigned tg = og / nx;
            if (og + 1u == (tg + 1u) * nx) xb_add(&bar[XB_TOPGEN], 1u);
            else XB_SPIN(xb_ld(&bar[XB_TOPGEN]) == tg, bar);
            __builtin_amdgcn_fence(__ATOMIC_ACQUIRE, "agent");
            xb_add(&bar[XB_XGEN(b.x)], 1u);
            asm volatile("s_waitcnt vmcnt(0)" ::: "memory");
        } else {
            XB_SPIN(xb_ld(&bar[XB_XGEN(b.x)]) == gen, bar);
            __builtin_amdgcn_fence(__ATOMIC_ACQUIRE, "agent");
            asm volatile("s_waitcnt vmcnt(0)" ::: "memory");
        }
    }
    __syncthreads();
}

constexpr int LDS_BYTES = 147456;
constexpr int MISC_OFF = 147456 - 256;
constexpr size_t CTL_ZERO_BYTES = 64 * 1024;
constexpr int CW_BAR = 4096;
struct Args { Params P; int ph_lo, ph_hi, li, pad; };
__global__ void __launch_bounds__(512, 2) mega_fwd(Args a) {
    extern __shared__ __attribute__((aligned(16))) unsigned char lds_raw[];
    float* lds = (float*)lds_raw;
    const Params& P = a.P;
    volatile LAS unsigned* MISC = (volatile LAS unsigned*)((LAS unsigned char*)lds_raw + MISC_OFF);
    if (threadIdx.x < 32) MISC[threadIdx.x] = 0u;
    __syncthreads();
    XcdBarrier bar = xcd_barrier_post((unsigned*)(P.ws + WS_CTL) + CW_BAR + a.li * XCD_BAR_WORDS, MISC + 8);
    const int lo = a.ph_lo, hi = a.ph_hi;
#define IN(k) (lo <= (k) && (k) < hi)
#define SEAM(k) do { if (IN(k) && IN((k) + 1)) xcd_barrier(bar); } while (0)
#ifdef ONLY_ATTN
    fa::attn_phase(P, lds_raw); return;
#endif
    if (IN(0)) ph_prep2(P, lds);
    SEAM(0);
#ifdef PROBE_BARS
    for (int i = 0; i < PROBE_BARS; ++i) xcd_barrier(bar);
#endif
    if (IN(1)) ph_norm1_2(P, lds);
    SEAM(1);
    if (IN(2)) ph_inproj_fast(P, lds_raw);
    SEAM(2);
    if (IN(3)) { ph_compress_fast(P, lds_raw); if (blockIdx.x >= 128 && blockIdx.x < 150) ph_bias13_gemm(P, lds_raw); ph_conv2(P, lds); xcd_barrier(bar); ph_compress2b(P, lds); }
    SEAM(3);
    if (IN(4)) fa::attn_phase(P, lds_raw);
    SEAM(4);
    if (IN(5)) ph_outproj_fast(P, lds_raw);
    SEAM(5);
    if (IN(6)) ph_ffn1_fast(P, lds_raw);
    SEAM(6);
    if (IN(7)) ph_ffn2_fast(P, lds_raw);
#undef IN
#undef SEAM
}

#ifndef N_LAUNCHES
#define N_LAUNCHES 1
#endif
extern "C" void kernel_launch(void* const* d_in, const int* in_sizes, int n_in, void* d_out, int out_size, void* d_ws, size_t ws_size, hipStream_t stream) {
    static int grid = 0;
    if (grid == 0) {
        if (n_in != 25 || out_size != MTOK * DM || ws_size < WS_END) { fprintf(stderr, "kernel_launch: unexpected shapes n_in %d out %d ws %zu\n", n_in, out_size, ws_size); grid = -1; return; }
        int dev = 0, cus = 0, per_cu = 0;
        if (hipGetDevice(&dev) != hipSuccess || hipDeviceGetAttribute(&cus, hipDeviceAttributeMultiprocessorCount, dev) != hipSuccess) { grid = -1; return; }
        if (hipFuncSetAttribute((const void*)mega_fwd, hipFuncAttributeMaxDynamicSharedMemorySize, LDS_BYTES) != hipSuccess) { fprintf(stderr, "kernel_launch: hipFuncSetAttribute failed\n"); grid = -1; return; }
        if (hipOccupancyMaxActiveBlocksPerMultiprocessor(&per_cu, (const void*)mega_fwd, 512, LDS_BYTES) != hipSuccess || per_cu < 1) { fprintf(stderr, "kernel_launch: occupancy query says %d\n", per_cu); per_cu = 1; }
        (void)hipGetLastError();
        grid = cus;
    }
    if (grid < 0) return;
    (void)hipMemsetAsync((char*)d_ws + WS_CTL, 0, CTL_ZERO_BYTES, stream);
    Args a{};
    const float** pp = (const float**)&a.P;
    for (int i = 0; i < 25; ++i) pp[i] = (const float*)d_in[i];
    a.P.out = (float*)d_out;
    a.P.ws = (unsigned char*)d_ws;
#ifdef PROBE_TWICE
    { a.li = 0; a.ph_lo = 0; a.ph_hi = 8; hipLaunchKernelGGL(mega_fwd, dim3(grid), dim3(512), LDS_BYTES, stream, a);
      (void)hipMemsetAsync((char*)d_ws + WS_CTL, 0, 4096, stream);
      a.li = 1; hipLaunchKernelGGL(mega_fwd, dim3(grid), dim3(512), LDS_BYTES, stream, a); return; }
#endif
#ifdef PROBE_PH
    { const int k = PROBE_PH;
      a.ph_lo = 0; a.ph_hi = k + 1; hipLaunchKernelGGL(mega_fwd, dim3(grid), dim3(512), LDS_BYTES, stream, a);
      a.li = 1; a.ph_lo = k; a.ph_hi = k + 1; hipLaunchKernelGGL(mega_fwd, dim3(grid), dim3(512), LDS_BYTES, stream, a);
      a.li = 2; a.ph_lo = k + 1; a.ph_hi = 8; if (k + 1 < 8) hipLaunchKernelGGL(mega_fwd, dim3(grid), dim3(512), LDS_BYTES, stream, a); return; }
#endif
    if (N_LAUNCHES == 1) { a.ph_lo = 0; a.ph_hi = 8; hipLaunchKernelGGL(mega_fwd, dim3(grid), dim3(512), LDS_BYTES, stream, a); }
    else for (int ph = 0; ph < 8; ++ph) { a.ph_lo = ph; a.ph_hi = ph + 1; hipLaunchKernelGGL(mega_fwd, dim3(grid), dim3(512), LDS_BYTES, stream, a); }
}
```

Before: 1.125 ms.

## Quantize FFN2 to FP8, add group-local syncs, move conv and compress2b onto MFMA

```diff
diff --git a/kernel.hip b/kernel.hip
--- a/kernel.hip
+++ b/kernel.hip
@@ -27,7 +27,9 @@
 constexpr size_t WS_Y = 40 * MiB;
 constexpr size_t WS_A2 = 232 * MiB;
 constexpr size_t WS_U = 296 * MiB;
+constexpr size_t WS_U8 = 384 * MiB;
 constexpr size_t WS_X1H = 168 * MiB;
+constexpr size_t WS_B13P = 141 * MiB;
 constexpr size_t WS_END = 472 * MiB;
 
 struct Params {
@@ -64,15 +66,18 @@
 typedef float f32x4 __attribute__((ext_vector_type(4)));
 typedef unsigned u32x4 __attribute__((ext_vector_type(4)));
 typedef unsigned u32x2 __attribute__((ext_vector_type(2)));
+typedef int i32x4 __attribute__((ext_vector_type(4)));
+typedef int i32x8 __attribute__((ext_vector_type(8)));
+typedef long i64x2 __attribute__((ext_vector_type(2)));
 constexpr int BM = 256, BK = 64, HALF = 128, HTB = HALF * BK * 2, STAGE_BYTES = 8 * HTB, NXCD = 8, WGM = 8;
 __host__ __device__ __forceinline__ int lds_byte(int r, int c) { const int st = (r >> 4) * 2 + (c >> 5), rr = r & 15, cc = c & 31, ob = rr * 64 + cc * 2; return st * 1024 + (ob ^ (((ob >> 9) & 1) << 5)); }
 __host__ __device__ __forceinline__ void stage_rc(int b, int& R, int& C) { const int st = b / 1024, sb = b % 1024, swz = sb ^ (((sb >> 9) & 1) << 5); R = (st >> 1) * 16 + swz / 64; C = (st & 1) * 32 + (swz % 64) / 2; }
 __host__ __device__ __forceinline__ int perm32(int rho) { const int n = rho >> 4, i = rho & 15; return 8 * (i >> 2) + 4 * n + (i & 3); }
 struct Unit { int pm, pn; };
 struct Gemm {
-    const h16* A; const h16* A2; const h16* Bt; int M, N, K, lda; size_t hstepA; int ldb;
-    DEVI const char* a_tile(const Unit& u) const { return A2 ? (const char*)((u.pn & 1) ? A2 : A) + (size_t)u.pm * 2 * hstepA + (size_t)(u.pn >> 1) * K * 2 : (const char*)A + (size_t)u.pm * 2 * hstepA; }
-    DEVI const char* b_tile(const Unit& u) const { return A2 ? (const char*)Bt + (size_t)(u.pn & 1) * 2 * HALF * ldb * 2 + (size_t)(u.pn >> 1) * K * 2 : (const char*)Bt + (size_t)u.pn * 2 * HALF * ldb * 2; }
+    const h16* A; const h16* A2; const h16* Bt; int M, N, K, lda; size_t hstepA; int ldb; int nsplit = 1;
+    DEVI const char* a_tile(const Unit& u) const { return A2 ? (const char*)((u.pn & 1) ? A2 : A) + (size_t)u.pm * 2 * hstepA + (size_t)(u.pn >> 1) * K * 2 : (const char*)A + (size_t)u.pm * 2 * hstepA + (size_t)(u.pn % nsplit) * K * 2; }
+    DEVI const char* b_tile(const Unit& u) const { return A2 ? (const char*)Bt + (size_t)(u.pn & 1) * 2 * HALF * ldb * 2 + (size_t)(u.pn >> 1) * K * 2 : (const char*)Bt + (size_t)(u.pn / nsplit) * 2 * HALF * ldb * 2 + (size_t)(u.pn % nsplit) * K * 2; }
 };
 struct StaticOrder {
     int nM, nN, nwg, G, c;
@@ -108,14 +113,21 @@
         __builtin_amdgcn_global_load_lds((const unsigned*)((const char*)(gbase) + (voff)[_i]), (FG_LAS unsigned*)(lds + (bufoff) + ldsw + _i * 8192), 16, 0, 0); } while (0)
 #define FG_LDA(dst, b, h) do { _Pragma("unroll") for (int m = 0; m < 4; ++m) _Pragma("unroll") for (int k = 0; k < 2; ++k) dst[m][k] = *(const FG_LAS h16x8*)(lds + FG_SA(b, h) + aoff + m * 2048 + k * 1024); } while (0)
 #define FG_LDB(dst, b, h) do { _Pragma("unroll") for (int n = 0; n < 2; ++n) _Pragma("unroll") for (int k = 0; k < 2; ++k) dst[n][k] = *(const FG_LAS h16x8*)(lds + FG_SB(b, h) + boff + n * 2048 + k * 1024); } while (0)
-#define FG_MMA(ai, bj, At, Bt) do { __builtin_amdgcn_s_setprio(1); _Pragma("unroll") for (int m = 0; m < 4; ++m) _Pragma("unroll") for (int n = 0; n < 2; ++n) _Pragma("unroll") for (int k = 0; k < 2; ++k) \
-        acc[ai][bj][m][n] = __builtin_amdgcn_mfma_f32_16x16x32_f16(Bt[n][k], At[m][k], acc[ai][bj][m][n], 0, 0, 0); __builtin_amdgcn_s_setprio(0); } while (0)
+#define FG_CAT8(v) __builtin_shufflevector(__builtin_bit_cast(i32x4, (v)[0]), __builtin_bit_cast(i32x4, (v)[1]), 0, 1, 2, 3, 4, 5, 6, 7)
+#define FG_MMA(ai, bj, At, Bt) do { __builtin_amdgcn_s_setprio(1); \
+        if constexpr (Epi::FP8) { _Pragma("unroll") for (int m = 0; m < 4; ++m) _Pragma("unroll") for (int n = 0; n < 2; ++n) { \
+            const i32x8 a8 = FG_CAT8(At[m]), b8 = FG_CAT8(Bt[n]); \
+            asm volatile("v_mfma_scale_f32_16x16x128_f8f6f4 %0, %1, %2, %0, %3, %3 op_sel_hi:[0,0,0]" : "+v"(acc[ai][bj][m][n]) : "v"(b8), "v"(a8), "v"(sc8)); } } \
+        else { _Pragma("unroll") for (int m = 0; m < 4; ++m) _Pragma("unroll") for (int n = 0; n < 2; ++n) _Pragma("unroll") for (int k = 0; k < 2; ++k) \
+            acc[ai][bj][m][n] = __builtin_amdgcn_mfma_f32_16x16x32_f16(Bt[n][k], At[m][k], acc[ai][bj][m][n], 0, 0, 0); } \
+        __builtin_amdgcn_s_setprio(0); } while (0)
 #define FG_WAIT_V(n) asm volatile("s_waitcnt vmcnt(" #n ")" ::: "memory")
 #define FG_WAIT_L(n) asm volatile("s_waitcnt lgkmcnt(" #n ")" ::: "memory")
 #define FG_BAR __builtin_amdgcn_s_barrier()
 #define FG_SCHED __builtin_amdgcn_sched_barrier(0)
     Unit cur, nxt; int ui = 0;
     if (!S.next(0, cur)) return;
+    int sc8 = 0x7F7F7F7F; asm volatile("" : "+v"(sc8));
     f32x4 acc[2][2][4][2];
 #pragma unroll
     for (int a = 0; a < 2; ++a)
@@ -176,6 +188,7 @@
             FG_WAIT_V(6); FG_BAR; FG_MMA(1, 1, At, B1); FG_BAR;
             }
         }
+        if constexpr (Epi::FP8) asm volatile("s_nop 15\n\ts_nop 15" ::: "memory");
         if constexpr (ALIGN_EPI) { if (wr == 0) FG_BAR; }
         E(acc, cur, wr, wc, fr, fq);
         if (!has_next) break;
@@ -199,6 +212,7 @@
 #undef FG_LDA
 #undef FG_LDB
 #undef FG_MMA
+#undef FG_CAT8
 #undef FG_WAIT_V
 #undef FG_WAIT_L
 #undef FG_BAR
@@ -210,6 +224,8 @@
 constexpr size_t WS_WOUT = 16 * MiB;
 constexpr size_t WS_W13 = 18 * MiB;
 constexpr size_t WS_W2 = 29 * MiB;
+constexpr size_t WS_W2Q = 37 * MiB;
+constexpr float U8_SCALE = 4.f, W2_SCALE = 512.f;
 constexpr size_t WS_WC1 = 35 * MiB;
 constexpr size_t WS_POSB = 9 * MiB;
 constexpr size_t WS_HID = 104 * MiB;
@@ -217,11 +233,12 @@
 DEVI int inproj_src(int nrow) {
     const int pn = nrow >> 8, tc = nrow & 255;
     if (pn < 5) { const int gi = 4 * pn + ((tc & 127) >> 5), d = 32 * (tc >> 7) + (tc & 31); return 64 * gi + d; }
-    if (pn < 11) return 1304 + 256 * (pn - 5) + tc;
+    if (pn < 7) return 1304 + 256 * (pn - 5) + tc;
+    if (pn < 11) return (tc < 128 ? 1816 : 2328) + 128 * (pn - 7) + (tc & 127);
     return tc < 24 ? 1280 + tc : -1;
 }
-template <class SRC>
-DEVI void transpose_item(const SRC& src, int K, h16* WT, float* scr, int item, int nblk, int lane) {
+template <class SRC, bool F8 = false>
+DEVI void transpose_item(const SRC& src, int K, h16* WT, float* scr, int item, int nblk, int lane, unsigned char* WT8 = nullptr) {
     const int kb = item / nblk, nb = item % nblk, k0 = 64 * kb, n0 = 32 * nb;
     float tv[32];
 #pragma unroll
@@ -232,6 +249,15 @@
     const int c = lane & 7;
 #pragma unroll
     for (int j = 0; j < 4; ++j) { const int n = (lane >> 3) + 8 * j; const float* s = scr + (8 * c) * 33 + n;
+        if constexpr (F8) {
+            float v[8];
+#pragma unroll
+            for (int q = 0; q < 8; ++q) v[q] = __builtin_amdgcn_fmed3f(s[q * 33] * W2_SCALE, -448.f, 448.f);
+            int p0 = 0, p1 = 0;
+            p0 = __builtin_amdgcn_cvt_pk_fp8_f32(v[0], v[1], p0, false); p0 = __builtin_amdgcn_cvt_pk_fp8_f32(v[2], v[3], p0, true);
+            p1 = __builtin_amdgcn_cvt_pk_fp8_f32(v[4], v[5], p1, false); p1 = __builtin_amdgcn_cvt_pk_fp8_f32(v[6], v[7], p1, true);
+            *(int2*)(WT8 + (size_t)(n0 + n) * K + k0 + 8 * c) = make_int2(p0, p1);
+        }
         h16x8 o;
 #pragma unroll
         for (int q = 0; q < 8; ++q) o[q] = (h16)s[q * 33];
@@ -243,14 +269,20 @@
 struct SrcW13 { const float *W1, *W3; DEVI float operator()(int k, int n) const { const int pn = n >> 8, tc = n & 255; return tc < 128 ? W1[(size_t)k * DFF + 128 * pn + tc] : W3[(size_t)k * DFF + 128 * pn + tc - 128]; } };
 struct SrcW2 { const float* W; DEVI float operator()(int k, int n) const { return W[(size_t)k * 1024 + n]; } };
 struct SrcWc1 { const float *Wk, *Wv; DEVI float operator()(int k, int n) const { return n < 256 ? Wk[(size_t)k * 256 + n] : Wv[(size_t)k * 256 + n - 256]; } };
+template <bool F8>
 struct EF_ffn2 {
     static constexpr bool PERM = true;
+    static constexpr bool FP8 = F8;
     const Params* P;
-    DEVI void operator()(const fg::f32x4 (&acc)[2][2][4][2], const fg::Unit& u, int wr, int wc, int fr, int fq) const {
+    int odd;
+    DEVI void operator()(const fg::f32x4 (&acc)[2][2][4][2], const fg::Unit& u, int wr, int wc, int fr_, int fq_) const {
+        int t_ = threadIdx.x; asm volatile("" : "+v"(t_));
+        const int fr = t_ & 15, fq = (t_ >> 4) & 3;
         const Params& p = *P;
         const float* mod = (const float*)(p.ws + WS_MOD);
-        const h16* X1 = (const h16*)(p.ws + WS_X1H);
-        const int b = (u.pm * 256) >> 11;
+        const h16* X1 = (const h16*)(p.ws + WS_A2);
+        const int b = 2 * (u.pm >> 3) + odd, row0 = b * 2048 + (u.pm & 7) * 256;
+        constexpr float osc = F8 ? 1.f / (U8_SCALE * W2_SCALE) : 1.f;
 #pragma unroll
         for (int bj = 0; bj < 2; ++bj) {
             const int col = u.pn * 256 + 128 * bj + 32 * wc + 8 * fq;
@@ -258,20 +290,25 @@
 #pragma unroll
             for (int ai = 0; ai < 2; ++ai)
 #pragma unroll
-                for (int m = 0; m < 4; ++m) xv[ai][m] = *(const h16x8*)(X1 + (size_t)(u.pm * 256 + 128 * ai + 64 * wr + 16 * m + fr) * 1024 + col);
-            fg::f32x4 g2[2];
-#pragma unroll
-            for (int n = 0; n < 2; ++n) g2[n] = *(const fg::f32x4*)(mod + b * 6144 + 5120 + col + 4 * n);
+                for (int m = 0; m < 4; ++m) xv[ai][m] = *(const h16x8*)(X1 + (size_t)(row0 + 128 * ai + 64 * wr + 16 * m + fr) * 1024 + col);
+            fg::f32x4 g2[2], rg[2];
+#pragma unroll
+            for (int n = 0; n < 2; ++n) {
+                g2[n] = *(const fg::f32x4*)(mod + b * 6144 + 5120 + col + 4 * n) * osc;
+                rg[n] = *(const fg::f32x4*)(p.norm2_gain + col + 4 * n) * (*(const fg::f32x4*)(mod + b * 6144 + 4096 + col + 4 * n) + 1.f);
+#pragma unroll
+                for (int i = 0; i < 4; ++i) rg[n][i] = rg[n][i] != 0.f ? __builtin_amdgcn_rcpf(rg[n][i]) : 0.f;
+            }
 #pragma unroll
             for (int ai = 0; ai < 2; ++ai)
 #pragma unroll
                 for (int m = 0; m < 4; ++m) {
-                    float* op = p.out + (size_t)(u.pm * 256 + 128 * ai + 64 * wr + 16 * m + fr) * 1024 + col;
+                    float* op = p.out + (size_t)(row0 + 128 * ai + 64 * wr + 16 * m + fr) * 1024 + col;
 #pragma unroll
                     for (int n = 0; n < 2; ++n) {
                         fg::f32x4 o;
 #pragma unroll
-                        for (int i = 0; i < 4; ++i) o[i] = (float)xv[ai][m][4 * n + i] + g2[n][i] * acc[ai][bj][m][n][i];
+                        for (int i = 0; i < 4; ++i) o[i] = (float)xv[ai][m][4 * n + i] * rg[n][i] + g2[n][i] * acc[ai][bj][m][n][i];
                         *(fg::f32x4*)(op + 4 * n) = o;
                     }
                 }
@@ -279,71 +316,105 @@
     }
 };
 DEVI void ph_ffn2_fast(const Params& P, unsigned char* lds_raw) {
-    fg::Gemm g{(const h16*)(P.ws + WS_U), nullptr, (const h16*)(P.ws + WS_W2), MTOK, 1024, DFF, DFF, (size_t)128 * DFF * 2, DFF};
-    fg::StaticOrder S; S.init(MTOK, 1024, gridDim.x, blockIdx.x);
-    EF_ffn2 E{&P};
-    fg::gemm_phase<EF_ffn2>((FG_LAS unsigned char*)lds_raw, g, S, E);
+    fg::StaticOrder S; S.init(MTOK / 2, 1024, gridDim.x, blockIdx.x);
+    {
+        fg::Gemm g{(const h16*)(P.ws + WS_U), nullptr, (const h16*)(P.ws + WS_W2Q), MTOK / 2, 1024, DFF / 2, DFF / 2, (size_t)128 * DFF, DFF / 2};
+        EF_ffn2<true> E{&P, 0};
+        fg::gemm_phase<EF_ffn2<true>>((FG_LAS unsigned char*)lds_raw, g, S, E);
+    }
+    {
+        fg::Gemm g{(const h16*)(P.ws + WS_U8), nullptr, (const h16*)(P.ws + WS_W2Q), MTOK / 2, 1024, DFF / 2, DFF / 2, (size_t)128 * DFF, DFF / 2};
+        EF_ffn2<true> E{&P, 1};
+        fg::gemm_phase<EF_ffn2<true>>((FG_LAS unsigned char*)lds_raw, g, S, E);
+    }
 }
 
 struct EF_ffn1 {
     static constexpr bool PERM = true;
+    static constexpr bool FP8 = false;
     const Params* P;
+    FG_LAS unsigned char* lds;
+    static constexpr int L_RSTD = 131072, L_BIAS = 131072 + 1024, L_FLAG = 131072 + 1024 + 11264;
     DEVI void operator()(const fg::f32x4 (&acc)[2][2][4][2], const fg::Unit& u, int wr, int wc, int fr, int fq) const {
         const Params& p = *P;
-        const float* bias13 = (const float*)(p.ws + WS_BIAS13);
-        const float* SSQ = (const float*)(p.ws + WS_SSQ2);
-        h16* U = (h16*)(p.ws + WS_U);
         const int b = (u.pm * 256) >> 11, col = 128 * u.pn + 32 * wc + 8 * fq;
-        fg::f32x4 sq[2][4];
+        if (*(volatile FG_LAS int*)(lds + L_FLAG) != u.pm) {
+            __syncthreads();
+            const int t = threadIdx.x;
+            if (t < 256) {
+                const float* sq = (const float*)(p.ws + WS_SSQ2) + (size_t)(u.pm * 256 + t) * 16;
+                const fg::f32x4 s0 = *(const fg::f32x4*)sq, s1 = *(const fg::f32x4*)(sq + 4), s2 = *(const fg::f32x4*)(sq + 8), s3 = *(const fg::f32x4*)(sq + 12);
+                const float g0 = (s0[0] + s0[1]) + (s0[2] + s0[3]), g1 = (s1[0] + s1[1]) + (s1[2] + s1[3]), g2 = (s2[0] + s2[1]) + (s2[2] + s2[3]), g3 = (s3[0] + s3[1]) + (s3[2] + s3[3]);
+                ((FG_LAS float*)(lds + L_RSTD))[t] = rsqrtf(((g0 + g1) + (g2 + g3)) * (1.f / 1024.f) + EPSF);
+            }
+            const float* bias13 = (const float*)(p.ws + WS_B13P) + b * 5632;
+            for (int c = t; c < 704; c += 512) {
+                fg::f32x4 pa[4], pb[4];
+#pragma unroll
+                for (int ks = 0; ks < 4; ++ks) { pa[ks] = *(const fg::f32x4*)(bias13 + (size_t)ks * 16 * 5632 + 8 * c); pb[ks] = *(const fg::f32x4*)(bias13 + (size_t)ks * 16 * 5632 + 8 * c + 4); }
+                const fg::f32x4 v0 = (pa[0] + pa[1]) + (pa[2] + pa[3]), v1 = (pb[0] + pb[1]) + (pb[2] + pb[3]);
+                h16x8 o;
+#pragma unroll
+                for (int i = 0; i < 4; ++i) { o[i] = (h16)v0[i]; o[4 + i] = (h16)v1[i]; }
+                *(FG_LAS h16x8*)(lds + L_BIAS + 16 * c) = o;
+            }
+            if (t == 0) *(volatile FG_LAS int*)(lds + L_FLAG) = u.pm;
+            __syncthreads();
+        }
+        float rstd[2][4];
 #pragma unroll
         for (int ai = 0; ai < 2; ++ai)
 #pragma unroll
-            for (int m = 0; m < 4; ++m) sq[ai][m] = *(const fg::f32x4*)(SSQ + (size_t)(u.pm * 256 + 128 * ai + 64 * wr + 16 * m + fr) * 16 + 4 * fq);
-        fg::f32x4 b1[2], b3[2];
-#pragma unroll
-        for (int n = 0; n < 2; ++n) { b1[n] = *(const fg::f32x4*)(bias13 + b * 5632 + col + 4 * n); b3[n] = *(const fg::f32x4*)(bias13 + b * 5632 + 2816 + col + 4 * n); }
-        float rstd[2][4];
-#pragma unroll
-        for (int ai = 0; ai < 2; ++ai)
-#pragma unroll
-            for (int m = 0; m < 4; ++m) {
-                float s = (sq[ai][m][0] + sq[ai][m][1]) + (sq[ai][m][2] + sq[ai][m][3]);
-                s += __shfl_xor(s, 16); s += __shfl_xor(s, 32);
-                rstd[ai][m] = rsqrtf(s * (1.f / 1024.f) + EPSF);
-            }
+            for (int m = 0; m < 4; ++m) rstd[ai][m] = ((const FG_LAS float*)(lds + L_RSTD))[128 * ai + 64 * wr + 16 * m + fr];
+        const h16x8 b1h = *(const FG_LAS h16x8*)(lds + L_BIAS + 2 * col), b3h = *(const FG_LAS h16x8*)(lds + L_BIAS + 2 * (2816 + col));
 #pragma unroll
         for (int ai = 0; ai < 2; ++ai)
 #pragma unroll
             for (int m = 0; m < 4; ++m) {
                 const int row = u.pm * 256 + 128 * ai + 64 * wr + 16 * m + fr;
-                h16x8 o;
+                float o[8];
 #pragma unroll
                 for (int n = 0; n < 2; ++n)
 #pragma unroll
                     for (int i = 0; i < 4; ++i) {
-                        const float a = rstd[ai][m] * acc[ai][0][m][n][i] + b1[n][i];
-                        const float c = rstd[ai][m] * acc[ai][1][m][n][i] + b3[n][i];
-                        o[4 * n + i] = (h16)(silu_fast(a) * c);
+                        const float a = rstd[ai][m] * acc[ai][0][m][n][i] + (float)b1h[4 * n + i];
+                        const float c = rstd[ai][m] * acc[ai][1][m][n][i] + (float)b3h[4 * n + i];
+                        o[4 * n + i] = silu_fast(a) * c;
                     }
-                *(h16x8*)(U + (size_t)row * DFF + col) = o;
+                const size_t crow = (size_t)(b >> 1) * 2048 + (row & 2047);
+                if (true) {
+                    int p0 = 0, p1 = 0;
+#pragma unroll
+                    for (int i = 0; i < 8; ++i) o[i] = __builtin_amdgcn_fmed3f(o[i] * U8_SCALE, -448.f, 448.f);
+                    p0 = __builtin_amdgcn_cvt_pk_fp8_f32(o[0], o[1], p0, false); p0 = __builtin_amdgcn_cvt_pk_fp8_f32(o[2], o[3], p0, true);
+                    p1 = __builtin_amdgcn_cvt_pk_fp8_f32(o[4], o[5], p1, false); p1 = __builtin_amdgcn_cvt_pk_fp8_f32(o[6], o[7], p1, true);
+                    *(int2*)(p.ws + ((b & 1) ? WS_U8 : WS_U) + crow * DFF + col) = make_int2(p0, p1);
+                } else {
+                    h16x8 oh;
+#pragma unroll
+                    for (int i = 0; i < 8; ++i) oh[i] = (h16)o[i];
+                    *(h16x8*)((h16*)(p.ws + WS_U) + crow * DFF + col) = oh;
+                }
             }
     }
 };
 DEVI void ph_ffn1_fast(const Params& P, unsigned char* lds_raw) {
     fg::Gemm g{(const h16*)(P.ws + WS_A2), nullptr, (const h16*)(P.ws + WS_W13), MTOK, 5632, 1024, 1024, (size_t)128 * 1024 * 2, 1024};
     fg::StaticOrder S; S.init(MTOK, 5632, gridDim.x, blockIdx.x);
-    EF_ffn1 E{&P};
+    EF_ffn1 E{&P, (FG_LAS unsigned char*)lds_raw};
+    if (threadIdx.x == 0) *(volatile FG_LAS int*)((FG_LAS unsigned char*)lds_raw + EF_ffn1::L_FLAG) = -1;
+    __syncthreads();
     fg::gemm_phase<EF_ffn1>((FG_LAS unsigned char*)lds_raw, g, S, E);
 }
 
 struct EF_outproj {
     static constexpr bool PERM = true;
+    static constexpr bool FP8 = false;
     const Params* P;
     DEVI void operator()(const fg::f32x4 (&acc)[2][2][4][2], const fg::Unit& u, int wr, int wc, int fr, int fq) const {
         const Params& p = *P;
         const float* mod = (const float*)(p.ws + WS_MOD);
         h16* A2 = (h16*)(p.ws + WS_A2);
-        h16* X1 = (h16*)(p.ws + WS_X1H);
         float* SSQ = (float*)(p.ws + WS_SSQ2);
         const int b = (u.pm * 256) >> 11;
         float ss[2][4];
@@ -369,16 +440,15 @@
 #pragma unroll
                 for (int m = 0; m < 4; ++m) {
                     const int row = u.pm * 256 + 128 * ai + 64 * wr + 16 * m + fr;
-                    h16x8 xh, ah;
+                    h16x8 ah;
 #pragma unroll
                     for (int n = 0; n < 2; ++n) {
                         const fg::f32x4 x1 = xv[m][n] + g1[n] * acc[ai][bj][m][n];
                         const fg::f32x4 a = x1 * gs[n];
 #pragma unroll
-                        for (int i = 0; i < 4; ++i) { xh[4 * n + i] = (h16)x1[i]; ah[4 * n + i] = (h16)a[i]; }
+                        for (int i = 0; i < 4; ++i) ah[4 * n + i] = (h16)a[i];
                         ss[ai][m] += (x1[0] * x1[0] + x1[1] * x1[1]) + (x1[2] * x1[2] + x1[3] * x1[3]);
                     }
-                    *(h16x8*)(X1 + (size_t)row * 1024 + col) = xh;
                     *(h16x8*)(A2 + (size_t)row * 1024 + col) = ah;
                 }
             }
@@ -402,7 +472,10 @@
 
 struct EF_inproj {
     static constexpr bool PERM = true;
+    static constexpr bool FP8 = false;
     const Params* P;
+    FG_LAS unsigned char* lds;
+    static constexpr int L_GAIN = 131072;
     DEVI void operator()(const fg::f32x4 (&acc)[2][2][4][2], const fg::Unit& u, int wr, int wc, int fr, int fq) const {
         const Params& p = *P;
         const int pn = u.pn;
@@ -411,12 +484,12 @@
             const int kind = gi < 8 ? 0 : 1 + ((gi - 8) >> 1), g = gi & 1;
             const bool normed = (kind == 0 || kind == 3 || kind == 5);
             const float qsc = kind == 0 ? 0.125f * 1.4426950408889634f : 1.f;
-            const float* gn = kind == 0 ? p.q_gain : kind == 3 ? p.k_sel_gain : p.k_win_gain;
+            const FG_LAS float* gn = (const FG_LAS float*)(lds + L_GAIN) + (kind == 0 ? 0 : kind == 3 ? 64 : 128);
             fg::f32x4 gv[2][2];
 #pragma unroll
             for (int bj = 0; bj < 2; ++bj)
 #pragma unroll
-                for (int n = 0; n < 2; ++n) gv[bj][n] = normed ? *(const fg::f32x4*)(gn + 32 * bj + 8 * fq + 4 * n) : (fg::f32x4){1.f, 1.f, 1.f, 1.f};
+                for (int n = 0; n < 2; ++n) gv[bj][n] = normed ? *(const FG_LAS fg::f32x4*)(gn + 32 * bj + 8 * fq + 4 * n) : (fg::f32x4){1.f, 1.f, 1.f, 1.f};
             h16* base = (h16*)(p.ws + (kind == 0 ? WS_QH : kind == 1 ? WS_KCH : kind == 2 ? WS_VC : kind == 3 ? WS_KS : kind == 4 ? WS_VS : kind == 5 ? WS_KW : WS_VW));
 #pragma unroll
             for (int ai = 0; ai < 2; ++ai)
@@ -450,6 +523,23 @@
                         *(h16x8*)(dst + 32 * bj + 8 * fq) = o;
                     }
                 }
+        } else if (pn < 7) {
+            h16* BCX = (h16*)(p.ws + WS_BCX);
+#pragma unroll
+            for (int ai = 0; ai < 2; ++ai)
+#pragma unroll
+                for (int m = 0; m < 4; ++m) {
+                    const int row = u.pm * 256 + 128 * ai + 64 * wr + 16 * m + fr;
+#pragma unroll
+                    for (int bj = 0; bj < 2; ++bj) {
+                        h16x8 o;
+#pragma unroll
+                        for (int n = 0; n < 2; ++n)
+#pragma unroll
+                            for (int i = 0; i < 4; ++i) o[4 * n + i] = (h16)acc[ai][bj][m][n][i];
+                        *(h16x8*)(BCX + (size_t)row * 1024 + 256 * (pn - 5) + 128 * bj + 32 * wc + 8 * fq) = o;
+                    }
+                }
         } else if (pn < 11) {
             h16* BCX = (h16*)(p.ws + WS_BCX);
 #pragma unroll
@@ -457,15 +547,12 @@
 #pragma unroll
                 for (int m = 0; m < 4; ++m) {
                     const int row = u.pm * 256 + 128 * ai + 64 * wr + 16 * m + fr;
-#pragma unroll
-                    for (int bj = 0; bj < 2; ++bj) {
-                        h16x8 o;
-#pragma unroll
-                        for (int n = 0; n < 2; ++n)
-#pragma unroll
-                            for (int i = 0; i < 4; ++i) o[4 * n + i] = (h16)acc[ai][bj][m][n][i];
-                        *(h16x8*)(BCX + (size_t)row * 1536 + 256 * (pn - 5) + 128 * bj + 32 * wc + 8 * fq) = o;
-                    }
+                    h16x8 o;
+#pragma unroll
+                    for (int n = 0; n < 2; ++n)
+#pragma unroll
+                        for (int i = 0; i < 4; ++i) o[4 * n + i] = (h16)(acc[ai][0][m][n][i] * acc[ai][1][m][n][i]);
+                    *(h16x8*)(BCX + (size_t)row * 1024 + 512 + 128 * (pn - 7) + 32 * wc + 8 * fq) = o;
                 }
         } else {
             if (wc == 0 && fq < 3) {
@@ -485,31 +572,37 @@
 DEVI void ph_inproj_fast(const Params& P, unsigned char* lds_raw) {
     fg::Gemm g{(const h16*)(P.ws + WS_A1H), nullptr, (const h16*)(P.ws + WS_WIN), MTOK, 3072, 1024, 1024, (size_t)128 * 1024 * 2, 1024};
     fg::StaticOrder S; S.init(MTOK, 3072, gridDim.x, blockIdx.x);
-    EF_inproj E{&P};
+    EF_inproj E{&P, (FG_LAS unsigned char*)lds_raw};
+    if (threadIdx.x < 192) { const int k = threadIdx.x >> 6, d = threadIdx.x & 63; ((FG_LAS float*)((FG_LAS unsigned char*)lds_raw + EF_inproj::L_GAIN))[threadIdx.x] = (k == 0 ? P.q_gain : k == 1 ? P.k_sel_gain : P.k_win_gain)[d]; }
+    __syncthreads();
     fg::gemm_phase<EF_inproj>((FG_LAS unsigned char*)lds_raw, g, S, E);
 }
 
 constexpr size_t WS_SH2H = 140 * MiB;
 constexpr size_t WS_HIDP = 104 * MiB;
 struct EF_compress {
-    static constexpr bool PERM = false;
+    static constexpr bool PERM = true;
+    static constexpr bool FP8 = false;
     const Params* P;
     DEVI void operator()(const fg::f32x4 (&acc)[2][2][4][2], const fg::Unit& u, int wr, int wc, int fr, int fq) const {
         const Params& p = *P;
-        float* HID = (float*)(p.ws + WS_HIDP) + (size_t)(u.pn >> 1) * 4096 * 512 + 256 * (u.pn & 1);
-#pragma unroll
-        for (int bj = 0; bj < 2; ++bj)
-#pragma unroll
-            for (int n = 0; n < 2; ++n) {
-                const int col = 128 * bj + 32 * wc + 16 * n + 4 * fq;
-#pragma unroll
-                for (int ai = 0; ai < 2; ++ai)
-#pragma unroll
-                    for (int m = 0; m < 4; ++m) {
-                        const int row = u.pm * 256 + 128 * ai + 64 * wr + 16 * m + fr;
-                        *(fg::f32x4*)(HID + (size_t)row * 512 + col) = acc[ai][bj][m][n];
-                    }
-            }
+        h16* HID = (h16*)(p.ws + WS_HIDP) + (size_t)(u.pn >> 1) * 4096 * 512 + 256 * (u.pn & 1);
+#pragma unroll
+        for (int bj = 0; bj < 2; ++bj) {
+            const int col = 128 * bj + 32 * wc + 8 * fq;
+#pragma unroll
+            for (int ai = 0; ai < 2; ++ai)
+#pragma unroll
+                for (int m = 0; m < 4; ++m) {
+                    const int row = u.pm * 256 + 128 * ai + 64 * wr + 16 * m + fr;
+                    h16x8 o;
+#pragma unroll
+                    for (int n = 0; n < 2; ++n)
+#pragma unroll
+                        for (int i = 0; i < 4; ++i) o[4 * n + i] = (h16)acc[ai][bj][m][n][i];
+                    *(h16x8*)(HID + (size_t)row * 512 + col) = o;
+                }
+        }
     }
 };
 DEVI void ph_compress_fast(const Params& P, unsigned char* lds_raw) {
@@ -520,17 +613,22 @@
 }
 struct EF_bias13 {
     static constexpr bool PERM = true;
+    static constexpr bool FP8 = false;
     const Params* P;
     DEVI void operator()(const fg::f32x4 (&acc)[2][2][4][2], const fg::Unit& u, int wr, int wc, int fr, int fq) const {
         if (wr != 0) return;
-        float* bias13 = (float*)(P->ws + WS_BIAS13) + fr * 5632 + 128 * u.pn + 32 * wc + 8 * fq;
+        const int pn = u.pn >> 2, ks = u.pn & 3;
+        float* bias13 = (float*)(P->ws + WS_B13P) + (size_t)(ks * 16 + fr) * 5632 + 128 * pn + 32 * wc + 8 * fq;
 #pragma unroll
         for (int n = 0; n < 2; ++n) { *(fg::f32x4*)(bias13 + 4 * n) = acc[0][0][0][n]; *(fg::f32x4*)(bias13 + 2816 + 4 * n) = acc[0][1][0][n]; }
     }
 };
 DEVI void ph_bias13_gemm(const Params& P, unsigned char* lds_raw) {
-    fg::Gemm g{(const h16*)(P.ws + WS_SH2H), nullptr, (const h16*)(P.ws + WS_W13), 256, 5632, 1024, 1024, (size_t)128 * 1024 * 2, 1024};
-    fg::StaticOrder S; S.init(256, 5632, 22, (int)blockIdx.x - 128);
+    fg::Gemm g{(const h16*)(P.ws + WS_SH2H), nullptr, (const h16*)(P.ws + WS_W13), 256, 5632 * 4, 256, 1024, (size_t)128 * 1024 * 2, 1024, 4};
+    const bool wide = gridDim.x >= 216;
+    const int G = wide ? 88 : (int)gridDim.x, c = wide ? (int)blockIdx.x - 128 : (int)blockIdx.x;
+    if (c < 0 || c >= G) return;
+    fg::StaticOrder S; S.init(256, 5632 * 4, G, c);
     EF_bias13 E{&P};
     fg::gemm_phase<EF_bias13>((FG_LAS unsigned char*)lds_raw, g, S, E);
 }
@@ -593,7 +691,7 @@
         if (r < I_IN) { transpose_item(SrcWin{P.w_in}, 1024, (h16*)(P.ws + WS_WIN), scr, r, 96, lane); continue; } r -= I_IN;
         if (r < I_OUT) { transpose_item(SrcWout{P.w_out, P.attn_out_gain, P.conv_out_gain}, 1024, (h16*)(P.ws + WS_WOUT), scr, r, 32, lane); continue; } r -= I_OUT;
         if (r < I_13) { transpose_item(SrcW13{P.w_ff1, P.w_ff3}, 1024, (h16*)(P.ws + WS_W13), scr, r, 176, lane); continue; } r -= I_13;
-        if (r < I_2) { transpose_item(SrcW2{P.w_ff2}, DFF, (h16*)(P.ws + WS_W2), scr, r, 32, lane); continue; } r -= I_2;
+        if (r < I_2) { transpose_item<SrcW2, true>(SrcW2{P.w_ff2}, DFF, (h16*)(P.ws + WS_W2), scr, r, 32, lane, P.ws + WS_W2Q); continue; } r -= I_2;
         transpose_item(SrcWc1{P.w_ck1, P.w_cv1}, 2048, (h16*)(P.ws + WS_WC1), scr, r, 16, lane);
     }
 }
@@ -660,12 +758,14 @@
         ((float*)(P.ws + WS_POSB))[tid] = v;
     }
 }
+constexpr int CW_CONVQ2 = 128;
+constexpr unsigned CONV_P3 = 0;
 constexpr int CW_CONVQ = 64;
-DEVI void ph_conv2(const Params& P, float* lds) {
+DEVI void ph_conv2(const Params& P, float* lds, int tk, unsigned c0, unsigned c1) {
     const int lane = threadIdx.x & 63, wv = threadIdx.x >> 6;
     const h16* BCX = (const h16*)(P.ws + WS_BCX);
     h16* Y = (h16*)(P.ws + WS_Y);
-    unsigned* ticket = (unsigned*)(P.ws + WS_CTL) + CW_CONVQ;
+    unsigned* ticket = (unsigned*)(P.ws + WS_CTL) + tk;
     volatile unsigned* slot = (volatile unsigned*)lds;
     const int c = lane * 8;
     float cw[3][8];
@@ -677,29 +777,29 @@
         __syncthreads();
         if (threadIdx.x == 0) slot[0] = __hip_atomic_fetch_add(ticket, 1u, __ATOMIC_RELAXED, __HIP_MEMORY_SCOPE_AGENT);
         __syncthreads();
-        const unsigned chunk = slot[0];
-        if (chunk >= MTOK / 64) break;
+        const unsigned chunk = c0 + slot[0];
+        if (chunk >= c1) break;
         const int rowb = chunk * 64 + wv * 8, tb = rowb & 2047;
-        const h16* rb = BCX + (size_t)rowb * 1536;
+        const h16* rb = BCX + (size_t)rowb * 1024;
         float um1[8], um2[8];
         {
-            h16x8 ca = {}, xa = {}, cb = {}, xb = {};
-            if (tb >= 1) { ca = *(const h16x8*)(rb - 1536 + 512 + c); xa = *(const h16x8*)(rb - 1536 + 1024 + c); }
-            if (tb >= 2) { cb = *(const h16x8*)(rb - 3072 + 512 + c); xb = *(const h16x8*)(rb - 3072 + 1024 + c); }
-#pragma unroll
-            for (int i = 0; i < 8; ++i) { um1[i] = (float)ca[i] * (float)xa[i]; um2[i] = (float)cb[i] * (float)xb[i]; }
+            h16x8 ua = {}, ub = {};
+            if (tb >= 1) ua = *(const h16x8*)(rb - 1024 + 512 + c);
+            if (tb >= 2) ub = *(const h16x8*)(rb - 2048 + 512 + c);
+#pragma unroll
+            for (int i = 0; i < 8; ++i) { um1[i] = (float)ua[i]; um2[i] = (float)ub[i]; }
         }
 #pragma unroll
         for (int half = 0; half < 2; ++half) {
-            h16x8 bgv[4], cv[4], xv[4];
-#pragma unroll
-            for (int j = 0; j < 4; ++j) { const h16* r2 = rb + (size_t)(half * 4 + j) * 1536; bgv[j] = *(const h16x8*)(r2 + c); cv[j] = *(const h16x8*)(r2 + 512 + c); xv[j] = *(const h16x8*)(r2 + 1024 + c); }
+            h16x8 bgv[4], uv[4];
+#pragma unroll
+            for (int j = 0; j < 4; ++j) { const h16* r2 = rb + (size_t)(half * 4 + j) * 1024; bgv[j] = *(const h16x8*)(r2 + c); uv[j] = *(const h16x8*)(r2 + 512 + c); }
 #pragma unroll
             for (int j = 0; j < 4; ++j) {
                 float y[8], ssq = 0.f;
 #pragma unroll
                 for (int i = 0; i < 8; ++i) {
-                    const float u0 = (float)cv[j][i] * (float)xv[j][i];
+                    const float u0 = (float)uv[j][i];
                     y[i] = (float)bgv[j][i] * (um2[i] * cw[0][i] + um1[i] * cw[1][i] + u0 * cw[2][i]);
                     um2[i] = um1[i]; um1[i] = u0;
                     ssq += y[i] * y[i];
@@ -713,33 +813,76 @@
         }
     }
 }
-DEVI void ph_compress2b(const Params& P, float* lds) {
-    const int tid = threadIdx.x, lane = tid & 63, wv = tid >> 6;
+DEVI void ph_compress2b(const Params& P, unsigned char* lds_raw) {
+    FG_LAS unsigned char* lds = (FG_LAS unsigned char*)lds_raw;
+    const int tid = threadIdx.x, lane = tid & 63, wv = __builtin_amdgcn_readfirstlane(tid >> 6), fr = lane & 15, fq = lane >> 4;
     const int which = blockIdx.x & 1, nbw = (gridDim.x + 1 - which) >> 1, bw = blockIdx.x >> 1;
     const float* w2 = which ? P.w_cv2 : P.w_ck2;
-    for (int i = tid; i < 4096; i += 512) *(float4*)(lds + 4 * i) = *(const float4*)(w2 + 4 * i);
+    constexpr int WP = 264;
+    FG_LAS h16* W2T = (FG_LAS h16*)lds;
+    FG_LAS float* PS = (FG_LAS float*)(lds + 64 * WP * 2);
+    for (int i = tid; i < 256 * 16; i += 512) {
+        const int k = i >> 4, c4 = (i & 15) * 4;
+        const float4 v = *(const float4*)(w2 + k * 64 + c4);
+        W2T[(c4 + 0) * WP + k] = (h16)v.x; W2T[(c4 + 1) * WP + k] = (h16)v.y; W2T[(c4 + 2) * WP + k] = (h16)v.z; W2T[(c4 + 3) * WP + k] = (h16)v.w;
+    }
     __syncthreads();
-    const float* HID = (const float*)(P.ws + WS_HIDP);
-    const float* posb = (const float*)(P.ws + WS_POSB);
+    const h16* HID = (const h16*)(P.ws + WS_HIDP);
+    const float* posb = (const float*)(P.ws + WS_POSB) + 256 * which;
     h16* dst = (h16*)(P.ws + (which ? WS_VCC : WS_KCNH));
-    const float gain = P.k_cmp_gain[lane];
-    for (int r = bw * 8 + wv; r < 4096; r += nbw * 8) {
-        float o = 0.f;
-        if ((r & 127) < 127) {
-            float4 h4 = *(const float4*)(posb + 256 * which + 4 * lane);
-#pragma unroll
-            for (int ks = 0; ks < 4; ++ks) { const float4 t = *(const float4*)(HID + (size_t)ks * 4096 * 512 + (size_t)r * 512 + 256 * which + 4 * lane); h4.x += t.x; h4.y += t.y; h4.z += t.z; h4.w += t.w; }
-            h4.x = silu_fast(h4.x); h4.y = silu_fast(h4.y); h4.z = silu_fast(h4.z); h4.w = silu_fast(h4.w);
-#pragma unroll
-            for (int jj = 0; jj < 64; ++jj) {
-                o += __builtin_bit_cast(float, __builtin_amdgcn_readlane(__builtin_bit_cast(int, h4.x), jj)) * lds[(4 * jj + 0) * 64 + lane];
-                o += __builtin_bit_cast(float, __builtin_amdgcn_readlane(__builtin_bit_cast(int, h4.y), jj)) * lds[(4 * jj + 1) * 64 + lane];
-                o += __builtin_bit_cast(float, __builtin_amdgcn_readlane(__builtin_bit_cast(int, h4.z), jj)) * lds[(4 * jj + 2) * 64 + lane];
-                o += __builtin_bit_cast(float, __builtin_amdgcn_readlane(__builtin_bit_cast(int, h4.w), jj)) * lds[(4 * jj + 3) * 64 + lane];
-            }
-            if (which == 0) o = o * rsqrtf(wsum(o * o) * (1.f / 64.f) + EPSF) * gain;
-        }
-        if (which) { const __bf16 ob = (__bf16)o; dst[(size_t)r * 64 + lane] = __builtin_bit_cast(h16, ob); } else dst[(size_t)r * 64 + lane] = (h16)o;
+    const int rt = wv >> 2, ct = wv & 3;
+    const float gain = P.k_cmp_gain[16 * ct + fr];
+#pragma unroll 1
+    for (int rb = bw * 32; rb < 4096; rb += nbw * 32) {
+        const int row = rb + 16 * rt + fr;
+        fg::f32x4 acc = {0.f, 0.f, 0.f, 0.f};
+#pragma unroll
+        for (int half = 0; half < 2; ++half) {
+            h16x8 hv[4][4];
+#pragma unroll
+            for (int s4 = 0; s4 < 4; ++s4)
+#pragma unroll
+                for (int ks = 0; ks < 4; ++ks) hv[s4][ks] = *(const h16x8*)(HID + (size_t)ks * 4096 * 512 + (size_t)row * 512 + 256 * which + 32 * (4 * half + s4) + 8 * fq);
+#pragma unroll
+            for (int s4 = 0; s4 < 4; ++s4) {
+                const int k0 = 32 * (4 * half + s4) + 8 * fq;
+                const float4 p0 = *(const float4*)(posb + k0), p1 = *(const float4*)(posb + k0 + 4);
+                float pre[8] = {p0.x, p0.y, p0.z, p0.w, p1.x, p1.y, p1.z, p1.w};
+#pragma unroll
+                for (int ks = 0; ks < 4; ++ks)
+#pragma unroll
+                    for (int j = 0; j < 8; ++j) pre[j] += (float)hv[s4][ks][j];
+                h16x8 a8;
+#pragma unroll
+                for (int j = 0; j < 8; ++j) a8[j] = (h16)silu_fast(pre[j]);
+                const h16x8 b8 = *(const FG_LAS h16x8*)(W2T + (16 * ct + fr) * WP + k0);
+                acc = __builtin_amdgcn_mfma_f32_16x16x32_f16(a8, b8, acc, 0, 0, 0);
+            }
+        }
+#pragma unroll
+        for (int i = 0; i < 4; ++i) if (((rb + 16 * rt + 4 * fq + i) & 127) == 127) acc[i] = 0.f;
+        if (which == 0) {
+            float ss[4];
+#pragma unroll
+            for (int i = 0; i < 4; ++i) { float v = acc[i] * acc[i]; v += __shfl_xor(v, 1); v += __shfl_xor(v, 2); v += __shfl_xor(v, 4); v += __shfl_xor(v, 8); ss[i] = v; }
+            if (fr == 0) {
+#pragma unroll
+                for (int i = 0; i < 4; ++i) PS[(rt * 16 + 4 * fq + i) * 4 + ct] = ss[i];
+            }
+            __syncthreads();
+#pragma unroll
+            for (int i = 0; i < 4; ++i) {
+                const fg::f32x4 t = *(const FG_LAS fg::f32x4*)(PS + (rt * 16 + 4 * fq + i) * 4);
+                const float tot = (t[0] + t[1]) + (t[2] + t[3]);
+                acc[i] = acc[i] * rsqrtf(tot * (1.f / 64.f) + EPSF) * gain;
+            }
+            __syncthreads();
+        }
+#pragma unroll
+        for (int i = 0; i < 4; ++i) {
+            const size_t o = (size_t)(rb + 16 * rt + 4 * fq + i) * 64 + 16 * ct + fr;
+            if (which) { const __bf16 ob = (__bf16)acc[i]; dst[o] = __builtin_bit_cast(h16, ob); } else dst[o] = (h16)acc[i];
+        }
     }
 }
 
@@ -1123,6 +1266,20 @@
     __syncthreads();
 }
 
+constexpr int CW_GRP4 = 1024;
+constexpr size_t WS_XCCTAB = 512 * 1024;
+__device__ __forceinline__ void grp4_sync(unsigned* cnt, bool same_xcd, unsigned* tmo) {
+    asm volatile("s_waitcnt vmcnt(0)" ::: "memory");
+    __syncthreads();
+    if (threadIdx.x == 0) {
+        if (!same_xcd) { __builtin_amdgcn_fence(__ATOMIC_RELEASE, "agent"); asm volatile("s_waitcnt vmcnt(0)" ::: "memory"); }
+        xb_add(cnt, 1u);
+        XB_SPIN(xb_ld(cnt) < 4u, tmo);
+        __builtin_amdgcn_fence(__ATOMIC_ACQUIRE, "agent");
+        asm volatile("s_waitcnt vmcnt(0)" ::: "memory");
+    }
+    __syncthreads();
+}
 constexpr int LDS_BYTES = 147456;
 constexpr int MISC_OFF = 147456 - 256;
 constexpr size_t CTL_ZERO_BYTES = 64 * 1024;
@@ -1136,6 +1293,7 @@
     if (threadIdx.x < 32) MISC[threadIdx.x] = 0u;
     __syncthreads();
     XcdBarrier bar = xcd_barrier_post((unsigned*)(P.ws + WS_CTL) + CW_BAR + a.li * XCD_BAR_WORDS, MISC + 8);
+    if (threadIdx.x == 0) ((unsigned*)(P.ws + WS_XCCTAB))[blockIdx.x] = bar.x;
     const int lo = a.ph_lo, hi = a.ph_hi;
 #define IN(k) (lo <= (k) && (k) < hi)
 #define SEAM(k) do { if (IN(k) && IN((k) + 1)) xcd_barrier(bar); } while (0)
@@ -1151,14 +1309,23 @@
     SEAM(1);
     if (IN(2)) ph_inproj_fast(P, lds_raw);
     SEAM(2);
-    if (IN(3)) { ph_compress_fast(P, lds_raw); if (blockIdx.x >= 128 && blockIdx.x < 150) ph_bias13_gemm(P, lds_raw); ph_conv2(P, lds); xcd_barrier(bar); ph_compress2b(P, lds); }
+    if (IN(3)) { ph_compress_fast(P, lds_raw); ph_bias13_gemm(P, lds_raw); ph_conv2(P, lds, CW_CONVQ, 0u, CONV_P3); xcd_barrier(bar); ph_compress2b(P, lds_raw); }
     SEAM(3);
-    if (IN(4)) fa::attn_phase(P, lds_raw);
+    if (IN(4)) { fa::attn_phase(P, lds_raw); ph_conv2(P, lds, CW_CONVQ2, CONV_P3, MTOK / 64); }
     SEAM(4);
     if (IN(5)) ph_outproj_fast(P, lds_raw);
-    SEAM(5);
+    const bool g4 = gridDim.x == 256 && IN(4) && IN(7);
+    bool same_xcd = false; unsigned* g4cnt = nullptr;
+    if (g4) {
+        const int x8 = blockIdx.x & 7, p8 = (blockIdx.x >> 3) & 7;
+        const unsigned* tab = (const unsigned*)(P.ws + WS_XCCTAB);
+        const unsigned i0 = tab[x8 + 8 * p8], i1 = tab[x8 + 8 * (p8 + 8)], i2 = tab[x8 + 8 * (p8 + 16)], i3 = tab[x8 + 8 * (p8 + 24)];
+        same_xcd = (i0 == i1) && (i0 == i2) && (i0 == i3);
+        g4cnt = (unsigned*)(P.ws + WS_CTL) + CW_GRP4 + (x8 * 8 + p8) * 32;
+    }
+    if (g4) grp4_sync(g4cnt, same_xcd, bar.bar); else SEAM(5);
     if (IN(6)) ph_ffn1_fast(P, lds_raw);
-    SEAM(6);
+    if (g4) grp4_sync(g4cnt + 16, same_xcd, bar.bar); else SEAM(6);
     if (IN(7)) ph_ffn2_fast(P, lds_raw);
 #undef IN
 #undef SEAM
```

New measurement: 1.009 ms. -10.3%, faster.
